# Optimization experiments

Hardware: AMD Instinct MI355X
Metric: run time of the kernel (lower is better)

## Reference

```python
import math
import jax, jax.numpy as jnp
from jax import lax

D_MODEL = 1024
BATCH = 1
SEQ = 16384
DEPTH = 4

N_MIXERS = 4
RMS_EPS = 1e-6
D_FF = ((8 * D_MODEL // 3 + 255) // 256) * 256
DA_HEAD_DIM = 64
DA_HEADS = D_MODEL // (2 * DA_HEAD_DIM)
DA_QBLOCK = 128
RT_HEADS = 4
RT_KEY_DIM = D_MODEL // RT_HEADS
RT_VAL_DIM = 2 * RT_KEY_DIM
RT_CHUNK = 128
SG_WIDTH = 3 * D_MODEL
SG_GROUPS = 8
SG_CHUNK = 128
LRU_WIDTH = ((4 * D_MODEL // 3 + 255) // 256) * 256
LRU_BLOCK = 128
LRU_BLOCKS = LRU_WIDTH // LRU_BLOCK
CONV_WIDTH = 4
RG_C = 8.0


def _rms(x, gain):
    x32 = x.astype(jnp.float32)
    y = x32 * lax.rsqrt(jnp.mean(x32 * x32, axis=-1, keepdims=True) + RMS_EPS)
    return (y * gain.astype(jnp.float32)).astype(x.dtype)


def _swiglu(xn, w_in, w_out):
    a, b = jnp.split(xn @ w_in, 2, axis=-1)
    return (jax.nn.silu(a) * b) @ w_out


def _lambda_init(layer_idx):
    return 0.8 - 0.6 * math.exp(-0.3 * layer_idx)


def _diff_attention(xn, w_in, q_gain, k_gain, lam, subln, w_out, lam_init):
    B, T, _ = xn.shape
    H, Dh = DA_HEADS, DA_HEAD_DIM
    q, k, v = jnp.split(xn @ w_in, 3, axis=-1)
    q = _rms(q.reshape(B, T, H, 2, Dh), q_gain) * (Dh ** -0.5)
    k = _rms(k.reshape(B, T, H, 2, Dh), k_gain)
    q = q.transpose(0, 2, 3, 1, 4)
    k = k.transpose(0, 2, 3, 1, 4)
    v = v.reshape(B, T, H, 2 * Dh).transpose(0, 2, 1, 3)
    lam32 = lam.astype(jnp.float32)
    lmbda = (jnp.exp(jnp.sum(lam32[0] * lam32[1])) - jnp.exp(jnp.sum(lam32[2] * lam32[3]))
             + lam_init)
    slopes = 2.0 ** (-8.0 * jnp.arange(1, H + 1, dtype=jnp.float32) / H)
    nb = T // DA_QBLOCK
    q_blocks = q.reshape(B, H, 2, nb, DA_QBLOCK, Dh).transpose(3, 0, 1, 2, 4, 5)
    key_pos = jnp.arange(T)

    def block(args):
        qb, n = args
        q_pos = n * DA_QBLOCK + jnp.arange(DA_QBLOCK)
        s = jnp.einsum('bhmqd,bhmkd->bhmqk', qb, k, preferred_element_type=jnp.float32)
        dist = (q_pos[:, None] - key_pos[None, :]).astype(jnp.float32)
        bias = jnp.where(dist >= 0, -slopes[:, None, None] * dist, -jnp.inf)
        p = jax.nn.softmax(s + bias[None, :, None], axis=-1)
        a = p[:, :, 0] - lmbda * p[:, :, 1]
        return jnp.einsum('bhqk,bhkd->bhqd', a.astype(v.dtype), v)

    o = lax.map(block, (q_blocks, jnp.arange(nb)))
    o = o.transpose(1, 0, 3, 2, 4).reshape(B, T, H, 2 * Dh)
    o = _rms(o, subln) * (1.0 - lam_init)
    return o.reshape(B, T, H * 2 * Dh).astype(xn.dtype) @ w_out


def _retention(xn, w_in, subln, w_out):
    B, T, _ = xn.shape
    H, Dk, Dv, C = RT_HEADS, RT_KEY_DIM, RT_VAL_DIM, RT_CHUNK
    nc = T // C
    proj = xn @ w_in
    q, k, v, g = jnp.split(proj, [H * Dk, 2 * H * Dk, 2 * H * Dk + H * Dv], axis=-1)

    def to_chunks(t, d):
        t = t.astype(jnp.float32).reshape(B, T, H, d).transpose(0, 2, 1, 3)
        return t.reshape(B, H, nc, C, d).transpose(2, 0, 1, 3, 4)

    qc = to_chunks(q, Dk)
    kc = to_chunks(k, Dk) * (Dk ** -0.5)
    vc = to_chunks(v, Dv)
    gamma = 1.0 - 2.0 ** (-5.0 - jnp.arange(H, dtype=jnp.float32))
    log_g = jnp.log(gamma)
    idx = jnp.arange(C, dtype=jnp.float32)
    diff = idx[:, None] - idx[None, :]
    decay_intra = jnp.where(diff >= 0, jnp.exp(jnp.maximum(diff, 0.0) * log_g[:, None, None]), 0.0)
    xi = jnp.exp((idx + 1.0) * log_g[:, None])
    zeta = jnp.exp((C - 1.0 - idx) * log_g[:, None])
    g_chunk = jnp.exp(C * log_g)

    def step(R, inp):
        qq, kk, vv = inp
        att = jnp.einsum('bhqd,bhkd->bhqk', qq, kk) * decay_intra
        o = (jnp.einsum('bhqk,bhkv->bhqv', att, vv)
             + jnp.einsum('bhqd,bhdv->bhqv', qq, R) * xi[:, :, None])
        R = g_chunk[:, None, None] * R + jnp.einsum('bhkd,bhkv->bhdv', kk * zeta[:, :, None], vv)
        return R, o

    R0 = jnp.zeros((B, H, Dk, Dv), jnp.float32)
    _, o = lax.scan(step, R0, (qc, kc, vc))
    o = o.transpose(1, 0, 3, 2, 4).reshape(B, T, H, Dv)
    o = _rms(o, subln).reshape(B, T, H * Dv)
    return (jax.nn.silu(g.astype(jnp.float32)) * o).astype(xn.dtype) @ w_out


def _spatial_gating(xn, w_in, v_gain, w_s, b_s, w_out):
    B, T, _ = xn.shape
    C, G = SG_CHUNK, SG_GROUPS
    nc = T // C
    z = jax.nn.gelu(xn @ w_in)
    u, v = jnp.split(z, 2, axis=-1)
    v = _rms(v, v_gain).reshape(B, nc, C, G, SG_WIDTH // G)
    ws = w_s * jnp.tril(jnp.ones((C, C), w_s.dtype))
    mixed = jnp.einsum('gts,bnsgc->bntgc', ws, v) + jnp.transpose(b_s)[None, None, :, :, None]
    return (u * mixed.reshape(B, T, SG_WIDTH)) @ w_out


def _rglru_block(xn, w_in, conv_w, conv_b, w_a, b_a, w_x, b_x, lam, w_out):
    B, T, _ = xn.shape
    gate_br, xb = jnp.split(xn @ w_in, 2, axis=-1)
    gate = jax.nn.gelu(gate_br)
    xb = lax.conv_general_dilated(
        xb, conv_w[:, None, :].astype(xb.dtype), window_strides=(1,),
        padding=[(CONV_WIDTH - 1, 0)], dimension_numbers=('NWC', 'WIO', 'NWC'),
        feature_group_count=LRU_WIDTH) + conv_b
    xb = xb.astype(jnp.float32)
    xblk = xb.reshape(B, T, LRU_BLOCKS, LRU_BLOCK)
    r = jax.nn.sigmoid(jnp.einsum('btnc,ncd->btnd', xblk, w_a.astype(jnp.float32))
                       .reshape(B, T, LRU_WIDTH) + b_a)
    i = jax.nn.sigmoid(jnp.einsum('btnc,ncd->btnd', xblk, w_x.astype(jnp.float32))
                       .reshape(B, T, LRU_WIDTH) + b_x)
    log_a = -RG_C * r * jax.nn.softplus(-lam.astype(jnp.float32))
    a = jnp.exp(log_a)
    b = jnp.sqrt(jnp.maximum(-jnp.expm1(2.0 * log_a), 1e-12)) * (i * xb)

    def combine(c1, c2):
        a1, b1 = c1
        a2, b2 = c2
        return a1 * a2, a2 * b1 + b2

    _, h = lax.associative_scan(combine, (a, b), axis=1)
    return (h * gate.astype(jnp.float32)).astype(xn.dtype) @ w_out


def setup_inputs(seed: int = 0) -> dict:
    key = jax.random.key(seed)
    keys = iter(jax.random.split(key, 40))
    f32 = jnp.float32

    def nrm(shape, scale):
        return scale * jax.random.normal(next(keys), shape, f32)

    def gain(shape):
        return 1.0 + 0.02 * jax.random.normal(next(keys), shape, f32)

    na, nr, ns, nl = [len(range(m, DEPTH, N_MIXERS)) for m in range(N_MIXERS)]
    D = D_MODEL
    da_width = DA_HEADS * 2 * DA_HEAD_DIM
    rt_in = 2 * RT_HEADS * RT_KEY_DIM + 2 * RT_HEADS * RT_VAL_DIM
    inp = {}
    inp['x'] = jax.random.normal(next(keys), (BATCH, SEQ, D), f32)
    inp['ffn1_norm'] = gain((DEPTH, D))
    inp['ffn1_w_in'] = nrm((DEPTH, D, 2 * D_FF), D ** -0.5)
    inp['ffn1_w_out'] = nrm((DEPTH, D_FF, D), D_FF ** -0.5)
    inp['mix_norm'] = gain((DEPTH, D))
    inp['ffn2_norm'] = gain((DEPTH, D))
    inp['ffn2_w_in'] = nrm((DEPTH, D, 2 * D_FF), D ** -0.5)
    inp['ffn2_w_out'] = nrm((DEPTH, D_FF, D), D_FF ** -0.5)
    inp['da_w_in'] = nrm((na, D, 3 * da_width), D ** -0.5)
    inp['da_q_gain'] = gain((na, DA_HEAD_DIM))
    inp['da_k_gain'] = gain((na, DA_HEAD_DIM))
    inp['da_lambda'] = nrm((na, 4, DA_HEAD_DIM), 0.1)
    inp['da_subln'] = gain((na, 2 * DA_HEAD_DIM))
    inp['da_w_out'] = nrm((na, da_width, D), da_width ** -0.5)
    inp['rt_w_in'] = nrm((nr, D, rt_in), D ** -0.5)
    inp['rt_subln'] = gain((nr, RT_HEADS, RT_VAL_DIM))
    inp['rt_w_out'] = nrm((nr, RT_HEADS * RT_VAL_DIM, D), (RT_HEADS * RT_VAL_DIM) ** -0.5)
    inp['sg_w_in'] = nrm((ns, D, 2 * SG_WIDTH), D ** -0.5)
    inp['sg_v_gain'] = gain((ns, SG_WIDTH))
    inp['sg_w_s'] = nrm((ns, SG_GROUPS, SG_CHUNK, SG_CHUNK), SG_CHUNK ** -0.5)
    inp['sg_b_s'] = 1.0 + nrm((ns, SG_GROUPS, SG_CHUNK), 0.1)
    inp['sg_w_out'] = nrm((ns, SG_WIDTH, D), SG_WIDTH ** -0.5)
    inp['lr_w_in'] = nrm((nl, D, 2 * LRU_WIDTH), D ** -0.5)
    inp['lr_conv_w'] = nrm((nl, CONV_WIDTH, LRU_WIDTH), CONV_WIDTH ** -0.5)
    inp['lr_conv_b'] = nrm((nl, LRU_WIDTH), 0.01)
    inp['lr_w_a'] = nrm((nl, LRU_BLOCKS, LRU_BLOCK, LRU_BLOCK), LRU_BLOCK ** -0.5)
    inp['lr_b_a'] = nrm((nl, LRU_WIDTH), 0.01)
    inp['lr_w_x'] = nrm((nl, LRU_BLOCKS, LRU_BLOCK, LRU_BLOCK), LRU_BLOCK ** -0.5)
    inp['lr_b_x'] = nrm((nl, LRU_WIDTH), 0.01)
    a0 = jax.random.uniform(next(keys), (nl, LRU_WIDTH), f32, 0.9, 0.999)
    s = a0 ** (1.0 / RG_C)
    inp['lr_lambda'] = jnp.log(s) - jnp.log1p(-s)
    inp['lr_w_out'] = nrm((nl, LRU_WIDTH, D), LRU_WIDTH ** -0.5)
    return inp


def reference(x, ffn1_norm, ffn1_w_in, ffn1_w_out, mix_norm, ffn2_norm, ffn2_w_in, ffn2_w_out,
              da_w_in, da_q_gain, da_k_gain, da_lambda, da_subln, da_w_out,
              rt_w_in, rt_subln, rt_w_out,
              sg_w_in, sg_v_gain, sg_w_s, sg_b_s, sg_w_out,
              lr_w_in, lr_conv_w, lr_conv_b, lr_w_a, lr_b_a, lr_w_x, lr_b_x, lr_lambda, lr_w_out):
    for i in range(DEPTH):
        kind = i % N_MIXERS
        j = i // N_MIXERS
        h = x + 0.5 * _swiglu(_rms(x, ffn1_norm[i]), ffn1_w_in[i], ffn1_w_out[i])
        xn = _rms(h, mix_norm[i])
        if kind == 0:
            m = _diff_attention(xn, da_w_in[j], da_q_gain[j], da_k_gain[j], da_lambda[j],
                                da_subln[j], da_w_out[j], _lambda_init(i))
        elif kind == 1:
            m = _retention(xn, rt_w_in[j], rt_subln[j], rt_w_out[j])
        elif kind == 2:
            m = _spatial_gating(xn, sg_w_in[j], sg_v_gain[j], sg_w_s[j], sg_b_s[j], sg_w_out[j])
        else:
            m = _rglru_block(xn, lr_w_in[j], lr_conv_w[j], lr_conv_b[j], lr_w_a[j], lr_b_a[j],
                             lr_w_x[j], lr_b_x[j], lr_lambda[j], lr_w_out[j])
        h = h + m.astype(h.dtype)
        x = h + 0.5 * _swiglu(_rms(h, ffn2_norm[i]), ffn2_w_in[i], ffn2_w_out[i])
    return x
```

## Files before the change

### kernel.hip

```cpp
#include <hip/hip_runtime.h>
#include <hip/hip_cooperative_groups.h>
#include <cstdio>
#include <cstdint>
namespace cg = cooperative_groups;
namespace pg8 {
#define PG8_LAS __attribute__((address_space(3)))
typedef unsigned short bf16_t;
typedef short bf16x8 __attribute__((ext_vector_type(8)));
typedef float f32x4 __attribute__((ext_vector_type(4)));
typedef unsigned u32x4 __attribute__((ext_vector_type(4)));
constexpr int BM = 256, BK = 64, HALF = 128, HTB = HALF * BK * 2  , STAGE_BYTES = 8 * HTB, NXCD = 8, WGM = 8;

__host__ __device__ __forceinline__ int lds_byte(int r, int c) { const int st = (r >> 4) * 2 + (c >> 5), rr = r & 15, cc = c & 31, ob = rr * 64 + cc * 2; return st * 1024 + (ob ^ (((ob >> 9) & 1) << 5)); }
__host__ __device__ __forceinline__ void stage_rc(int b, int& R, int& C) { const int st = b / 1024, sb = b % 1024, swz = sb ^ (((sb >> 9) & 1) << 5); R = (st >> 1) * 16 + swz / 64; C = (st & 1) * 32 + (swz % 64) / 2; }
__host__ __device__ __forceinline__ int perm32(int rho) { const int n = rho >> 4, i = rho & 15; return 8 * (i >> 2) + 4 * n + (i & 3); }

struct Unit { int pm, pn, slot; };
struct Gemm { const bf16_t* A; const bf16_t* Bt; int M, N, K; };

struct StaticOrder {
    int nM, nN, nwg, G, c;
    __host__ __device__ void init(int M, int N, int G_, int c_) { nM = M / BM; nN = N / BM; nwg = nM * nN; G = G_; c = c_; }
    __host__ __device__ bool next(int i, Unit& u) const {
        const long L = (long)i * G + c; if (L >= nwg) return false;
        int wgid = (int)L; { const int q = nwg / NXCD, r = nwg % NXCD, xcd = wgid % NXCD, off = wgid / NXCD; wgid = (xcd < r ? xcd * (q + 1) : r * (q + 1) + (xcd - r) * q) + off; }
        const int nig = WGM * nN, gid = wgid / nig, fm = gid * WGM, gsz = (nM - fm) < WGM ? (nM - fm) : WGM;
        u.pm = fm + ((wgid % nig) % gsz); u.pn = (wgid % nig) / gsz; u.slot = i; return true;
    }
    __device__ __forceinline__ void a_ready(const Unit&) const {}
    __device__ __forceinline__ void done(const Unit&) const {}
};
__device__ __forceinline__ unsigned cvt_pk_bf16(float lo, float hi) { unsigned r; asm volatile("v_cvt_pk_bf16_f32 %0, %1, %2" : "=v"(r) : "v"(lo), "v"(hi)); return r; }
typedef float f32x2 __attribute__((ext_vector_type(2)));
__device__ __forceinline__ f32x2 gelu_pk(f32x2 v) {
    const f32x2 av = __builtin_elementwise_abs(v), d = av * 0.2316418882f + 1.0f;
    f32x2 t; t.x = __builtin_amdgcn_rcpf(d.x); t.y = __builtin_amdgcn_rcpf(d.y);
    f32x2 q = t * 0.5307027145f + (-0.7265760135f); q = q * t + 0.7107068705f; q = q * t + (-0.142248368f); q = q * t + 0.127414796f; q = q * t;
    const f32x2 s = (v * v) * (-0.72134752044f);
    f32x2 e; e.x = __builtin_amdgcn_exp2f(s.x); e.y = __builtin_amdgcn_exp2f(s.y);
    const f32x2 m = v * (q * e), r = v - m;
    f32x2 o; o.x = v.x < 0.f ? m.x : r.x; o.y = v.y < 0.f ? m.y : r.y; return o;
}
constexpr float RMS_EPS = 1e-6f;
constexpr float LOG2E = 1.4426950408889634f;
typedef unsigned u32x2 __attribute__((ext_vector_type(2)));
__device__ __forceinline__ float fast_sigmoid(float y) { return __builtin_amdgcn_rcpf(1.0f + __builtin_amdgcn_exp2f(-y * LOG2E)); }
__device__ __forceinline__ float silu_f(float x) { return x * fast_sigmoid(x); }
__device__ __forceinline__ float gelu_tanh_f(float x) { return x * fast_sigmoid(1.5957691216057308f * (x + 0.044715f * x * x * x)); }
__device__ __forceinline__ float row_sumsq16(const float* p16) { const f32x4* p = (const f32x4*)p16; const f32x4 a = p[0], b = p[1], c = p[2], d = p[3];
    return (((a[0] + a[1]) + (a[2] + a[3])) + ((b[0] + b[1]) + (b[2] + b[3]))) + (((c[0] + c[1]) + (c[2] + c[3])) + ((d[0] + d[1]) + (d[2] + d[3]))); }
constexpr int RSTD_OFF = 131072;
template <class Sched> __device__ __forceinline__ void rstd_table(PG8_LAS unsigned char* lds, const float* stat, const Sched& S, int tid) {
    if (tid < 256) {
        f32x4 v[8][4]; int nu = 0; Unit u;
#pragma unroll
        for (int i = 0; i < 8; ++i) { if (S.next(i, u)) { const f32x4* p = (const f32x4*)(stat + (size_t)(u.pm * BM + tid) * 16); v[i][0] = p[0]; v[i][1] = p[1]; v[i][2] = p[2]; v[i][3] = p[3]; nu = i + 1; }
            else { v[i][0] = v[i][1] = v[i][2] = v[i][3] = (f32x4){0.f, 0.f, 0.f, 0.f}; } }
#pragma unroll
        for (int i = 0; i < 8; ++i) if (i < nu) { const f32x4 a = v[i][0], b = v[i][1], c = v[i][2], d = v[i][3];
            const float s = (((a[0] + a[1]) + (a[2] + a[3])) + ((b[0] + b[1]) + (b[2] + b[3]))) + (((c[0] + c[1]) + (c[2] + c[3])) + ((d[0] + d[1]) + (d[2] + d[3])));
            ((PG8_LAS float*)(lds + RSTD_OFF))[i * 256 + tid] = __builtin_amdgcn_rsqf(s * (1.0f / 1024.0f) + RMS_EPS); }
        for (int i = 8; S.next(i, u); ++i) ((PG8_LAS float*)(lds + RSTD_OFF))[i * 256 + tid] = __builtin_amdgcn_rsqf(row_sumsq16(stat + (size_t)(u.pm * BM + tid) * 16) * (1.0f / 1024.0f) + RMS_EPS);
    }
    __syncthreads();
}
__device__ __forceinline__ void load_rstd(const PG8_LAS float* tab, const Unit& u, int wr, int fr, float (&rs)[2][4]) {
#pragma unroll
    for (int ai = 0; ai < 2; ++ai)
#pragma unroll
        for (int m = 0; m < 4; ++m) rs[ai][m] = tab[u.slot * 256 + ai * HALF + wr * 64 + m * 16 + fr];
}
struct EpiSwiGLU {
    static constexpr bool PERM = true, AFTER_DRAIN = false;
    bf16_t* H; const PG8_LAS float* tab;
    __device__ __forceinline__ void operator()(const f32x4 (&acc)[2][2][4][2], const Unit& u, int wr, int wc, int fr, int fq) const {
        const int row0 = u.pm * BM + wr * 64 + fr, col0 = u.pn * HALF + wc * 32 + 8 * fq;
        float rs[2][4]; load_rstd(tab, u, wr, fr, rs);
#pragma unroll
        for (int ai = 0; ai < 2; ++ai)
#pragma unroll
            for (int m = 0; m < 4; ++m) { const float r = rs[ai][m]; float h[8];
#pragma unroll
                for (int n = 0; n < 2; ++n)
#pragma unroll
                    for (int e = 0; e < 4; ++e) { const float a = acc[ai][0][m][n][e] * r, b = acc[ai][1][m][n][e] * r; h[4 * n + e] = silu_f(a) * b; }
                u32x4 w; w.x = cvt_pk_bf16(h[0], h[1]); w.y = cvt_pk_bf16(h[2], h[3]); w.z = cvt_pk_bf16(h[4], h[5]); w.w = cvt_pk_bf16(h[6], h[7]);
                *(u32x4*)(H + (size_t)(row0 + ai * HALF + m * 16) * 2816 + col0) = w; }
    }
};
struct EpiRes {
    static constexpr bool PERM = false, AFTER_DRAIN = false;
    float* out; bf16_t* xb; float* stat; float alpha; int fin;
    __device__ __forceinline__ void operator()(const f32x4 (&acc)[2][2][4][2], const Unit& u, int wr, int wc, int fr, int fq) const {
        const int row0 = u.pm * BM + wr * 64 + fr, col0 = u.pn * BM + wc * 32 + 4 * fq;
#pragma unroll
        for (int ai = 0; ai < 2; ++ai)
#pragma unroll
            for (int m = 0; m < 4; ++m) { const int row = row0 + ai * HALF + m * 16; const size_t off = (size_t)row * 1024 + col0; float ss = 0.f;
                u32x2 bs[2][2];
#pragma unroll
                for (int bj = 0; bj < 2; ++bj)
#pragma unroll
                    for (int n = 0; n < 2; ++n) bs[bj][n] = *(const u32x2*)(xb + off + bj * HALF + n * 16);
#pragma unroll
                for (int bj = 0; bj < 2; ++bj)
#pragma unroll
                    for (int n = 0; n < 2; ++n) { f32x4 o; o[0] = __uint_as_float(bs[bj][n].x << 16); o[1] = __uint_as_float(bs[bj][n].x & 0xffff0000u); o[2] = __uint_as_float(bs[bj][n].y << 16); o[3] = __uint_as_float(bs[bj][n].y & 0xffff0000u);
                        o = o + acc[ai][bj][m][n] * alpha; ss += (o[0] * o[0] + o[1] * o[1]) + (o[2] * o[2] + o[3] * o[3]);
                        if (fin) *(f32x4*)(out + off + bj * HALF + n * 16) = o;
                        else { u32x2 w; w.x = cvt_pk_bf16(o[0], o[1]); w.y = cvt_pk_bf16(o[2], o[3]); *(u32x2*)(xb + off + bj * HALF + n * 16) = w; } }
                ss += __shfl_xor(ss, 16); ss += __shfl_xor(ss, 32);
                if (fq == 0) stat[(size_t)row * 16 + u.pn * 4 + wc] = ss; }
    }
};
template <int MODE> struct EpiRoute {
    static constexpr bool PERM = true, AFTER_DRAIN = false;
    bf16_t *d0, *d1, *d2, *d3; const PG8_LAS float* tab; float* stat2; const float *g0, *g1;
    __device__ __forceinline__ void operator()(const f32x4 (&acc)[2][2][4][2], const Unit& u, int wr, int wc, int fr, int fq) const {
        const int row0 = u.pm * BM + wr * 64 + fr; const int pn = u.pn;
        float rs[2][4]; load_rstd(tab, u, wr, fr, rs);
        if (MODE == 0 && pn < 8) {
            const bool isq = pn < 4; bf16_t* dst = isq ? d0 : d1; const float* gp = isq ? g0 : g1; const float sc = isq ? 0.125f * LOG2E : 1.0f;
            f32x4 gv[2][2];
#pragma unroll
            for (int bj = 0; bj < 2; ++bj)
#pragma unroll
                for (int n = 0; n < 2; ++n) gv[bj][n] = *(const f32x4*)(gp + 32 * bj + 8 * fq + 4 * n);
            const int colb = 256 * (pn & 3) + 64 * wc + 8 * fq;
#pragma unroll
            for (int ai = 0; ai < 2; ++ai)
#pragma unroll
                for (int m = 0; m < 4; ++m) { const float r = rs[ai][m]; f32x4 v[2][2]; float ss = 0.f;
#pragma unroll
                    for (int bj = 0; bj < 2; ++bj)
#pragma unroll
                        for (int n = 0; n < 2; ++n) { v[bj][n] = acc[ai][bj][m][n] * r; ss += (v[bj][n][0] * v[bj][n][0] + v[bj][n][1] * v[bj][n][1]) + (v[bj][n][2] * v[bj][n][2] + v[bj][n][3] * v[bj][n][3]); }
                    ss += __shfl_xor(ss, 16); ss += __shfl_xor(ss, 32);
                    const float nr = __builtin_amdgcn_rsqf(ss * (1.0f / 64.0f) + RMS_EPS) * sc;
                    bf16_t* rowp = dst + (size_t)(row0 + ai * HALF + m * 16) * 1024 + colb;
#pragma unroll
                    for (int bj = 0; bj < 2; ++bj) { const f32x4 a = v[bj][0] * gv[bj][0] * nr, b = v[bj][1] * gv[bj][1] * nr;
                        u32x4 w; w.x = cvt_pk_bf16(a[0], a[1]); w.y = cvt_pk_bf16(a[2], a[3]); w.z = cvt_pk_bf16(b[0], b[1]); w.w = cvt_pk_bf16(b[2], b[3]);
                        *(u32x4*)(rowp + 32 * bj) = w; } }
            return;
        }
        bf16_t* dst; int pitch, tile; int act = 0; float sc = 1.0f; bool sq = false;
        if (MODE == 0) { dst = d2; pitch = 1024; tile = pn - 8; }
        else if (MODE == 1) { if (pn < 4) { dst = d0; pitch = 1024; tile = pn; } else if (pn < 8) { dst = d1; pitch = 1024; tile = pn - 4; sc = 0.0625f; } else if (pn < 16) { dst = d2; pitch = 2048; tile = pn - 8; } else { dst = d3; pitch = 2048; tile = pn - 16; act = 1; } }
        else if (MODE == 2) { act = 2; pitch = 3072; if (pn < 12) { dst = d0; tile = pn; } else { dst = d1; tile = pn - 12; sq = true; } }
        else { dst = d0; pitch = 3072; tile = pn; }
        const int colb = 256 * tile + 32 * wc + 8 * fq;
#pragma unroll
        for (int ai = 0; ai < 2; ++ai)
#pragma unroll
            for (int m = 0; m < 4; ++m) { const int row = row0 + ai * HALF + m * 16; const float r = rs[ai][m] * sc; float ss = 0.f;
                bf16_t* rowp = dst + (size_t)row * pitch + colb;
#pragma unroll
                for (int bj = 0; bj < 2; ++bj) { float h[8];
#pragma unroll
                    for (int n = 0; n < 2; ++n)
#pragma unroll
                        for (int e = 0; e < 4; ++e) { float x = acc[ai][bj][m][n][e] * r; if (MODE == 1) { if (act == 1) x = silu_f(x); } if (MODE == 2) { x = gelu_tanh_f(x); ss += x * x; } h[4 * n + e] = x; }
                    u32x4 w; w.x = cvt_pk_bf16(h[0], h[1]); w.y = cvt_pk_bf16(h[2], h[3]); w.z = cvt_pk_bf16(h[4], h[5]); w.w = cvt_pk_bf16(h[6], h[7]);
                    *(u32x4*)(rowp + bj * HALF) = w; }
                if (MODE == 2) { ss += __shfl_xor(ss, 16); ss += __shfl_xor(ss, 32); if (sq && fq == 0) stat2[(size_t)row * 48 + tile * 4 + wc] = ss; } }
    }
};
template <class Epi, class Sched, bool ALIGN_EPI = false, bool SP2 = false>
__device__ __forceinline__ void gemm_phase(PG8_LAS unsigned char* lds, const Gemm g, const Sched& S, const Epi& E) {
    int tid_o = threadIdx.x; asm volatile("" : "+v"(tid_o)); const int tid = tid_o, wid = __builtin_amdgcn_readfirstlane(tid >> 6), lane = tid & 63, wr = wid >> 2, wc = wid & 3, fr = lane & 15, fq = lane >> 4;
    const int K = g.K, nt = K / BK;
    unsigned voffA[2], voffB[2];
#pragma unroll
    for (int i = 0; i < 2; ++i) { int R, C; stage_rc(tid * 16 + i * 8192, R, C); const int Rb = Epi::PERM ? ((R & ~31) + perm32(R & 31)) : R;
        voffA[i] = (unsigned)(R * K + C) * 2u; voffB[i] = (unsigned)(Rb * K + C) * 2u; }
    const size_t kstep = (size_t)(BK * 2);
    const size_t hstep = (size_t)HALF * K * 2;
    const size_t tstep = 2 * hstep;
    const unsigned ldsw = (unsigned)wid * 1024u;
    const int aoff = lds_byte(wr * 64 + fr, fq * 8), boff = lds_byte(wc * 32 + fr, fq * 8);
#define PG8_SA(b, h) (((b) * 2 + (h)) * HTB)
#define PG8_SB(b, h) ((4 + (b) * 2 + (h)) * HTB)
#define PG8_STAGE(bufoff, gbase, voff) do { _Pragma("unroll") for (int _i = 0; _i < 2; ++_i) \
        __builtin_amdgcn_global_load_lds((const unsigned*)((const char*)(gbase) + (voff)[_i]), (PG8_LAS unsigned*)(lds + (bufoff) + ldsw + _i * 8192), 16, 0, 0); } while (0)
#define PG8_LDA(dst, b, h) do { _Pragma("unroll") for (int m = 0; m < 4; ++m) _Pragma("unroll") for (int k = 0; k < 2; ++k) dst[m][k] = *(const PG8_LAS bf16x8*)(lds + PG8_SA(b, h) + aoff + m * 2048 + k * 1024); } while (0)
#define PG8_LDB(dst, b, h) do { _Pragma("unroll") for (int n = 0; n < 2; ++n) _Pragma("unroll") for (int k = 0; k < 2; ++k) dst[n][k] = *(const PG8_LAS bf16x8*)(lds + PG8_SB(b, h) + boff + n * 2048 + k * 1024); } while (0)
#define PG8_MMA(ai, bj, At, Bt) do { __builtin_amdgcn_s_setprio(1); _Pragma("unroll") for (int m = 0; m < 4; ++m) _Pragma("unroll") for (int n = 0; n < 2; ++n) _Pragma("unroll") for (int k = 0; k < 2; ++k) \
        acc[ai][bj][m][n] = __builtin_amdgcn_mfma_f32_16x16x32_bf16(Bt[n][k], At[m][k], acc[ai][bj][m][n], 0, 0, 0); __builtin_amdgcn_s_setprio(0); } while (0)
#define PG8_WAIT_V(n) asm volatile("s_waitcnt vmcnt(" #n ")" ::: "memory")
#define PG8_WAIT_L(n) asm volatile("s_waitcnt lgkmcnt(" #n ")" ::: "memory")
#define PG8_BAR __builtin_amdgcn_s_barrier()
#define PG8_SCHED __builtin_amdgcn_sched_barrier(0)
    Unit cur, nxt; int ui = 0;
    if (!S.next(0, cur)) return;
    f32x4 acc[2][2][4][2];
#pragma unroll
    for (int a = 0; a < 2; ++a)
#pragma unroll
        for (int b = 0; b < 2; ++b)
#pragma unroll
            for (int m = 0; m < 4; ++m)
#pragma unroll
                for (int n = 0; n < 2; ++n) acc[a][b][m][n] = (f32x4){0.f, 0.f, 0.f, 0.f};
    bf16x8 At[4][2], B0[2][2], B1[2][2];
    const char* cA = (const char*)g.A + (size_t)cur.pm * tstep; const char* cB = (const char*)g.Bt + (size_t)cur.pn * tstep;
    S.a_ready(cur);
    if constexpr (SP2) {
        PG8_STAGE(PG8_SB(0, 0), cB, voffB); PG8_STAGE(PG8_SB(0, 1), cB + hstep, voffB); PG8_STAGE(PG8_SA(0, 0), cA, voffA); PG8_STAGE(PG8_SA(0, 1), cA + hstep, voffA);
        if (wr == 1) PG8_BAR;
        PG8_WAIT_V(2); PG8_BAR;
        PG8_STAGE(PG8_SB(1, 0), cB + kstep, voffB); PG8_STAGE(PG8_SA(1, 0), cA + kstep, voffA); PG8_STAGE(PG8_SB(1, 1), cB + hstep + kstep, voffB);
        PG8_WAIT_V(6); PG8_BAR;
    } else {
        PG8_STAGE(PG8_SB(0, 0), cB, voffB); PG8_STAGE(PG8_SA(0, 0), cA, voffA); PG8_STAGE(PG8_SB(0, 1), cB + hstep, voffB); PG8_STAGE(PG8_SA(0, 1), cA + hstep, voffA);
        if (wr == 1) PG8_BAR;
        PG8_WAIT_V(4); PG8_BAR;
        PG8_STAGE(PG8_SB(1, 0), cB + kstep, voffB); PG8_STAGE(PG8_SA(1, 0), cA + kstep, voffA); PG8_STAGE(PG8_SB(1, 1), cB + hstep + kstep, voffB);
        PG8_WAIT_V(6); PG8_BAR;
    }
    for (;;) {
        const bool has_next = S.next(ui + 1, nxt);
        const char* nA = has_next ? (const char*)g.A + (size_t)nxt.pm * tstep : cA; const char* nB = has_next ? (const char*)g.Bt + (size_t)nxt.pn * tstep : cB;
        for (int t = 0; t < nt; t += 2) {
            const bool last = (t == nt - 2);
            const char* a1 = cA + (size_t)(t + 1) * kstep;
            const char* a2 = last ? nA : cA + (size_t)(t + 2) * kstep; const char* b2 = last ? nB : cB + (size_t)(t + 2) * kstep;
            const char* a3 = a2 + kstep; const char* b3 = b2 + kstep;
            if (last && has_next) S.a_ready(nxt);
            if constexpr (SP2) {
            PG8_LDB(B0, 0, 0); PG8_LDB(B1, 0, 1); PG8_SCHED; PG8_LDA(At, 0, 0); PG8_STAGE(PG8_SA(1, 1), a1 + hstep, voffA);
            PG8_WAIT_V(8); PG8_WAIT_L(0); PG8_BAR; PG8_MMA(0, 0, At, B0); PG8_MMA(0, 1, At, B1); PG8_BAR; PG8_SCHED;
            PG8_LDA(At, 0, 1); PG8_STAGE(PG8_SB(0, 0), b2, voffB); PG8_STAGE(PG8_SB(0, 1), b2 + hstep, voffB); PG8_STAGE(PG8_SA(0, 0), a2, voffA);
            PG8_WAIT_V(8); PG8_WAIT_L(0); PG8_BAR; PG8_MMA(1, 0, At, B0); PG8_MMA(1, 1, At, B1); PG8_BAR; PG8_SCHED;
            PG8_LDB(B0, 1, 0); PG8_LDB(B1, 1, 1); PG8_SCHED; PG8_LDA(At, 1, 0); PG8_STAGE(PG8_SA(0, 1), a2 + hstep, voffA);
            PG8_WAIT_V(8); PG8_WAIT_L(0); PG8_BAR; PG8_MMA(0, 0, At, B0); PG8_MMA(0, 1, At, B1); PG8_BAR; PG8_SCHED;
            PG8_LDA(At, 1, 1); PG8_STAGE(PG8_SB(1, 0), b3, voffB); PG8_STAGE(PG8_SB(1, 1), b3 + hstep, voffB); PG8_STAGE(PG8_SA(1, 0), a3, voffA);
            PG8_WAIT_V(8); PG8_WAIT_L(0); PG8_BAR; PG8_MMA(1, 0, At, B0); PG8_MMA(1, 1, At, B1); PG8_BAR; PG8_SCHED;
            } else {
            PG8_LDB(B0, 0, 0); PG8_SCHED; PG8_LDA(At, 0, 0); PG8_STAGE(PG8_SA(1, 1), a1 + hstep, voffA);
            PG8_WAIT_L(8); PG8_BAR; PG8_WAIT_L(0); PG8_MMA(0, 0, At, B0); PG8_BAR; PG8_SCHED;
            PG8_LDB(B1, 0, 1); PG8_STAGE(PG8_SB(0, 0), b2, voffB);
            PG8_BAR; PG8_WAIT_L(0); PG8_MMA(0, 1, At, B1); PG8_BAR;
            PG8_LDA(At, 0, 1); PG8_STAGE(PG8_SA(0, 0), a2, voffA);
            PG8_BAR; PG8_WAIT_L(0); PG8_MMA(1, 0, At, B0); PG8_BAR; PG8_SCHED;
            PG8_STAGE(PG8_SB(0, 1), b2 + hstep, voffB);
            PG8_WAIT_V(6); PG8_BAR; PG8_MMA(1, 1, At, B1); PG8_BAR;
            PG8_LDB(B0, 1, 0); PG8_SCHED; PG8_LDA(At, 1, 0); PG8_STAGE(PG8_SA(0, 1), a2 + hstep, voffA);
            PG8_WAIT_L(8); PG8_BAR; PG8_WAIT_L(0); PG8_MMA(0, 0, At, B0); PG8_BAR; PG8_SCHED;
            PG8_LDB(B1, 1, 1); PG8_STAGE(PG8_SB(1, 0), b3, voffB);
            PG8_BAR; PG8_WAIT_L(0); PG8_MMA(0, 1, At, B1); PG8_BAR;
            PG8_LDA(At, 1, 1); PG8_STAGE(PG8_SA(1, 0), a3, voffA);
            PG8_BAR; PG8_WAIT_L(0); PG8_MMA(1, 0, At, B0); PG8_BAR; PG8_SCHED;
            PG8_STAGE(PG8_SB(1, 1), b3 + hstep, voffB);
            PG8_WAIT_V(6); PG8_BAR; PG8_MMA(1, 1, At, B1); PG8_BAR;
            }
        }
        if constexpr (ALIGN_EPI) { if (wr == 0) PG8_BAR; }
        if constexpr (!Epi::AFTER_DRAIN) { E(acc, cur, wr, wc, fr, fq); S.done(cur); }
        if (!has_next) break;
#pragma unroll
        for (int a = 0; a < 2; ++a)
#pragma unroll
            for (int b = 0; b < 2; ++b)
#pragma unroll
                for (int m = 0; m < 4; ++m)
#pragma unroll
                    for (int n = 0; n < 2; ++n) acc[a][b][m][n] = (f32x4){0.f, 0.f, 0.f, 0.f};
        cur = nxt; cA = nA; cB = nB; ++ui;
        if constexpr (ALIGN_EPI) { if (wr == 1) PG8_BAR; }
    }
    PG8_WAIT_V(0);
    if constexpr (!ALIGN_EPI) { if (wr == 0) PG8_BAR; }
    PG8_BAR;
    if constexpr (Epi::AFTER_DRAIN) { E.fused(acc, cur, wr, wc, fr, fq, lds, wid, lane); S.done(cur); }
#undef PG8_SA
#undef PG8_SB
#undef PG8_STAGE
#undef PG8_LDA
#undef PG8_LDB
#undef PG8_MMA
#undef PG8_WAIT_V
#undef PG8_WAIT_L
#undef PG8_BAR
#undef PG8_SCHED
}
}
#include <hip/hip_bf16.h>
#include <cmath>
namespace attn_body {
using bf16=__hip_bfloat16;
using bf16x8=__attribute__((ext_vector_type(8)))short;
using s16x4=__attribute__((ext_vector_type(4)))short;
using f32x16=__attribute__((ext_vector_type(16)))float;
using u32x4=__attribute__((ext_vector_type(4)))unsigned;
constexpr int SEQ=16384,D=64,DM=1024;
constexpr int NW=8,QBLK=32,QB=QBLK*NW,KVBLK=64,NQB=SEQ/QB;
constexpr int ATTN_PITCH=DM, ATTN_UNIT_ROWS=QB;
__device__ __forceinline__ int crow(int r,int hi){return (r&3)+8*(r>>2)+4*hi;}
#define SBAR() __builtin_amdgcn_sched_barrier(0)
__device__ __forceinline__ void cmask(f32x16&p0,f32x16&p1,int jb,int qrel,int hi){
  const float NEG=-INFINITY; int kb=64*jb+4*hi;
  #pragma unroll
  for(int r=0;r<16;++r){int kv=kb+(r&3)+8*(r>>2); if(kv>qrel)p0[r]=NEG; if(kv+32>qrel)p1[r]=NEG;}
}

constexpr int NSLOT=3, SLOTB=8192;
constexpr int LDS_K=0, LDS_V=NSLOT*SLOTB, LDS_WS=2*NSLOT*SLOTB, LDS_OST=LDS_WS+NW*64*4, LDS_BYTES=LDS_OST+NW*4096;
constexpr float C2=0.125f*1.4426950408889634f;
__device__ __forceinline__ void glds16(const void*gsrc,unsigned lds_dst){unsigned keep;
  asm volatile("s_mov_b32 %0, m0\n\ts_mov_b32 m0, %2\n\ts_nop 0\n\tglobal_load_lds_dwordx4 %1, off\n\ts_mov_b32 m0, %0":"=&s"(keep):"v"(gsrc),"s"(lds_dst):"memory");}
__device__ __forceinline__ float max3f(float a,float b,float c){float r;asm("v_max3_f32 %0, %1, %2, %3":"=v"(r):"v"(a),"v"(b),"v"(c));return r;}
__device__ __forceinline__ float max2f(float a,float b){float r;asm("v_max_f32_e32 %0, %1, %2":"=v"(r):"v"(a),"v"(b));return r;}
__device__ __forceinline__ float fadd_s(float a,float b){float r;asm("v_add_f32_e32 %0, %1, %2":"=v"(r):"v"(a),"v"(b));return r;}
__device__ __forceinline__ float fsub_s(float a,float b){float r;asm("v_sub_f32_e32 %0, %1, %2":"=v"(r):"v"(a),"v"(b));return r;}
typedef float f32x2_t __attribute__((ext_vector_type(2))); typedef __bf16 bf16x2_t __attribute__((ext_vector_type(2)));
__device__ __forceinline__ unsigned cvtpk_s(float lo,float hi){f32x2_t v={lo,hi};bf16x2_t b=__builtin_convertvector(v,bf16x2_t);return __builtin_bit_cast(unsigned,b);}
#define WAIT_BAR(N) asm volatile("s_waitcnt vmcnt(" #N ") lgkmcnt(0)\n\ts_barrier":::"memory")

__device__ __forceinline__ void qkt(f32x16&p0,f32x16&p1,const char*Kslot,const bf16x8*qr,const f32x16&negm,int r32,int hi){
  const char*kb=Kslot+hi*1024+r32*16;
  #pragma unroll
  for(int d0=0;d0<4;++d0){
    const bf16x8 b0=*reinterpret_cast<const bf16x8*>(kb+d0*2048);
    const bf16x8 b1=*reinterpret_cast<const bf16x8*>(kb+d0*2048+512);
    if(d0==0){p0=__builtin_amdgcn_mfma_f32_32x32x16_bf16(b0,qr[0],negm,0,0,0);p1=__builtin_amdgcn_mfma_f32_32x32x16_bf16(b1,qr[0],negm,0,0,0);}
    else{p0=__builtin_amdgcn_mfma_f32_32x32x16_bf16(b0,qr[d0],p0,0,0,0);p1=__builtin_amdgcn_mfma_f32_32x32x16_bf16(b1,qr[d0],p1,0,0,0);}}
}
typedef __attribute__((address_space(3))) const char* lds_cptr;
typedef short v4i16_t __attribute__((ext_vector_type(4)));
__device__ __forceinline__ void kload8(bf16x8*kf,lds_cptr kp){
  kf[0]=*(const __attribute__((address_space(3))) bf16x8*)(kp);      kf[1]=*(const __attribute__((address_space(3))) bf16x8*)(kp+512);
  kf[2]=*(const __attribute__((address_space(3))) bf16x8*)(kp+2048); kf[3]=*(const __attribute__((address_space(3))) bf16x8*)(kp+2560);
  kf[4]=*(const __attribute__((address_space(3))) bf16x8*)(kp+4096); kf[5]=*(const __attribute__((address_space(3))) bf16x8*)(kp+4608);
  kf[6]=*(const __attribute__((address_space(3))) bf16x8*)(kp+6144); kf[7]=*(const __attribute__((address_space(3))) bf16x8*)(kp+6656);
}
__device__ __forceinline__ void kload2(bf16x8*kf,lds_cptr kp,int j){ kf[2*j]=*(const __attribute__((address_space(3))) bf16x8*)(kp+j*2048); kf[2*j+1]=*(const __attribute__((address_space(3))) bf16x8*)(kp+j*2048+512); }
__device__ __forceinline__ s16x4 vtr(lds_cptr p){ return __builtin_bit_cast(s16x4,__builtin_amdgcn_ds_read_tr16_b64_v4i16((__attribute__((address_space(3))) v4i16_t*)p)); }
__device__ __forceinline__ float rowmax(const f32x16&p0,const f32x16&p1){
  float a=max3f(p0[0],p0[1],p1[0]),b=max3f(p0[2],p0[3],p1[1]);a=max3f(a,p1[2],p1[3]);
  #pragma unroll
  for(int r=4;r<16;r+=4){a=max3f(a,p0[r],p0[r+1]);b=max3f(b,p0[r+2],p0[r+3]);a=max3f(a,p1[r],p1[r+1]);b=max3f(b,p1[r+2],p1[r+3]);}
  const float m=max2f(a,b);
  auto rr=__builtin_amdgcn_permlane32_swap(__float_as_uint(m),__float_as_uint(m),false,false);
  return max2f(__uint_as_float(rr[0]),__uint_as_float(rr[1]));
}
__device__ __forceinline__ void pv(f32x16*o,int vb,bf16x8 pa0,bf16x8 pa1,bf16x8 pa2,bf16x8 pa3){
  #pragma unroll
  for(int d0=0;d0<2;++d0){s16x4 lo[4],hi[4];
    #pragma unroll
    for(int ks=0;ks<4;++ks){
      asm volatile("ds_read_b64_tr_b16 %0,%1 offset:%c2":"=&v"(lo[ks]):"v"(vb),"i"(d0*4096+ks*1024):"memory");
      asm volatile("ds_read_b64_tr_b16 %0,%1 offset:%c2":"=&v"(hi[ks]):"v"(vb),"i"(d0*4096+ks*1024+512):"memory");}
    asm volatile("s_waitcnt lgkmcnt(0)":::"memory");SBAR();
    #define PK(k) (bf16x8){lo[k][0],lo[k][1],lo[k][2],lo[k][3],hi[k][0],hi[k][1],hi[k][2],hi[k][3]}
    o[d0]=__builtin_amdgcn_mfma_f32_32x32x16_bf16(pa0,PK(0),o[d0],0,0,0);
    o[d0]=__builtin_amdgcn_mfma_f32_32x32x16_bf16(pa1,PK(1),o[d0],0,0,0);
    o[d0]=__builtin_amdgcn_mfma_f32_32x32x16_bf16(pa2,PK(2),o[d0],0,0,0);
    o[d0]=__builtin_amdgcn_mfma_f32_32x32x16_bf16(pa3,PK(3),o[d0],0,0,0);
    #undef PK
  }
}

#ifndef ATTN_STORE16
#define ATTN_STORE16(p,v) (*(u32x4*)(p)=(v))
#endif
template<int THRL> __device__ __forceinline__ void attn_unit(int qb,int t0,float sl2,const bf16*Qh,const bf16*__restrict__ Kh0,const bf16*__restrict__ Vh0,bf16*Oh,char*shm){
  int tid_o=threadIdx.x; asm volatile("":"+v"(tid_o)); const int tid=tid_o,lane=tid&63,r32=lane&31,hi=lane>>5; const int wid=__builtin_amdgcn_readfirstlane(tid>>6);
  const int q0=qb*QB;
  const bf16*Qw=Qh+(long)(q0+wid*QBLK)*DM;
  const bf16*Kh=Kh0+(long)t0*KVBLK*DM,*Vh=Vh0+(long)t0*KVBLK*DM;
  const unsigned lds0=(unsigned)(uintptr_t)shm;
  float*wsf=(float*)(shm+LDS_WS)+wid*64;
  const bf16*ksrc=Kh+(long)lane*DM+wid*8;
  const bf16*vsrc=Vh+(long)(16*(wid&3)+(lane>>2))*DM+(wid>>2)*32+(lane&3)*8;
  const unsigned kdst=lds0+LDS_K+wid*1024, vdst=lds0+LDS_V+wid*1024;
  #define DMA_K(t,slot) glds16(ksrc+(long)(t)*KVBLK*DM,(unsigned)__builtin_amdgcn_readfirstlane(kdst+(slot)))
  #define DMA_V(t,slot) glds16(vsrc+(long)(t)*KVBLK*DM,(unsigned)__builtin_amdgcn_readfirstlane(vdst+(slot)))
  const int vb0=(int)(lds0+LDS_V)+((lane>>4)&1)*32+(lane&3)*8+(4*hi+((lane&15)>>2))*64;
  const char*Kbase=shm+LDS_K; bf16x8 kf[8];
  const lds_cptr shm3=(lds_cptr)shm; const lds_cptr kp0=shm3+LDS_K+hi*1024+r32*16; const lds_cptr vp0=shm3+LDS_V+((lane>>4)&1)*32+(lane&3)*8+(4*hi+((lane&15)>>2))*64;
  const int NT=(q0+QB)/KVBLK-t0;
  DMA_K(0,0);DMA_V(0,0);DMA_K(1,SLOTB);
  bf16x8 qr[4];
  #pragma unroll
  for(int d0=0;d0<4;++d0)qr[d0]=*reinterpret_cast<const bf16x8*>(&Qw[(long)r32*DM+d0*16+hi*8]);
  float mhat=0.f,l_reg=0.f;f32x16 o[2];o[0]=f32x16{};o[1]=f32x16{};f32x16 negm=f32x16{};asm volatile("":"+v"(negm));
  const int qrel=wid*QBLK+r32;
  const float sl32=32.f*sl2, sl64=64.f*sl2; const float bt0=sl2*(float)(64*t0+4*hi-(q0+qrel));
  #define CMASK(P0,P1,t) do{int jb_=(t)-(NT-4); if(jb_>=0)cmask(P0,P1,jb_,qrel,hi);}while(0)
  bool resc=false;
  #define START(P0,P1) do{ const float rm=rowmax(P0,P1); resc=false; \
    { const float dl=rm; mhat=fadd_s(mhat,dl); \
      _Pragma("unroll") for(int r=0;r<16;++r){P0[r]=fsub_s(P0[r],dl);P1[r]=fsub_s(P1[r],dl);} \
      _Pragma("unroll") for(int r=0;r<16;++r)negm[r]=(bt0+sl64-mhat)+sl2*(float)((r&3)+8*(r>>2)); asm volatile("":"+v"(negm)); } \
    _Pragma("unroll") for(int r=0;r<16;++r)P0[r]=__builtin_amdgcn_exp2f(P0[r]); }while(0)
  #define RESC() do{ if(resc){ asm volatile("s_waitcnt lgkmcnt(0)":::"memory"); \
      _Pragma("unroll") for(int d_=0;d_<2;++d_) _Pragma("unroll") for(int r=0;r<16;++r)o[d_][r]*=wsf[crow(r,hi)]; } }while(0)
  f32x16 pA0,pA1,pB0,pB1;
  int sl_prev=0,sl_cur=0,sl_next=SLOTB;
  #define ROT() do{sl_prev=sl_cur;sl_cur=sl_next;sl_next=(sl_next==(NSLOT-1)*SLOTB)?0:sl_next+SLOTB;}while(0)
  DMA_K(2,2*SLOTB);
  WAIT_BAR(3);
  qkt(pA0,pA1,Kbase,qr,negm,r32,hi);asm volatile("s_nop 15\n\ts_nop 7":"+v"(pA0),"+v"(pA1));
  _Pragma("unroll") for(int r=0;r<16;++r){const float bb=bt0+sl2*(float)((r&3)+8*(r>>2)); pA0[r]+=bb; pA1[r]+=bb+sl32;}
  CMASK(pA0,pA1,0);
  START(pA0,pA1);
  _Pragma("unroll") for(int r=0;r<16;++r)pA1[r]=__builtin_amdgcn_exp2f(pA1[r]);
  WAIT_BAR(0);
  DMA_K(3,0);DMA_V(1,SLOTB);
  ROT();
  kload8(kf,kp0+sl_cur);
  WAIT_BAR(2);
  s16x4 vlo[8],vhi[8]; u32x4 pw0,pw1,pw2,pw3;
  #define PKW(P,B) cvtpk_s(P[B],P[B+1])
  #define PAF(k) __builtin_bit_cast(bf16x8,pw##k)
  #define VFR(i) (bf16x8){vlo[i][0],vlo[i][1],vlo[i][2],vlo[i][3],vhi[i][0],vhi[i][1],vhi[i][2],vhi[i][3]}
  #define PIN(x) asm volatile("":"+v"(x))
  #define MX3(a,b,c) __builtin_fmaxf(__builtin_fmaxf((a),(b)),(c))
  #define GAPA(MF,A0,A1,A2,A3,W0,W1,PW) do{ MF; sacc+=A0; sacc+=A1; sacc+=A2; sacc+=A3; PIN(sacc); W0; W1; PIN(PW); SBAR(); }while(0)
  #define EX(v) __builtin_amdgcn_exp2f(v)
  #define GAPB(MF,X,B) do{ MF; X[B]=EX(X[B]); X[B+1]=EX(X[B+1]); X[B+2]=EX(X[B+2]); X[B+3]=EX(X[B+3]); PIN(X); SBAR(); }while(0)
  #define VRD(i) do{ vlo[i]=vtr(vp_+(((i)>>2)*4096+((i)&3)*1024)); vhi[i]=vtr(vp_+(((i)>>2)*4096+((i)&3)*1024+512)); }while(0)
  #define KRD(G,j) do{ if(G){ kload2(kf,kp0+sl_next,j); SBAR(); } }while(0)
  #define STEP(C0,C1,P0,P1,t,GK,GV,GL) do{ SBAR(); \
    const lds_cptr vp_=vp0+sl_prev; \
    VRD(0); SBAR(); float sacc=(P0[0]+P0[1]); \
    GAPA(C0=__builtin_amdgcn_mfma_f32_32x32x16_bf16(kf[0],qr[0],negm,0,0,0), P0[2],P0[3],P0[4],P0[5],     pw0[0]=PKW(P0,0), pw0[1]=PKW(P0,2), pw0); \
    VRD(4); SBAR(); GAPA(C1=__builtin_amdgcn_mfma_f32_32x32x16_bf16(kf[1],qr[0],negm,0,0,0), P0[6],P0[7],P0[8],P0[9],     pw0[2]=PKW(P0,4), pw0[3]=PKW(P0,6), pw0); \
    VRD(1); SBAR(); GAPA(C0=__builtin_amdgcn_mfma_f32_32x32x16_bf16(kf[2],qr[1],C0,0,0,0),   P0[10],P0[11],P0[12],P0[13], pw1[0]=PKW(P0,8), pw1[1]=PKW(P0,10), pw1); \
    VRD(5); SBAR(); GAPA(C1=__builtin_amdgcn_mfma_f32_32x32x16_bf16(kf[3],qr[1],C1,0,0,0),   P0[14],P0[15],P1[0],P1[1],   pw1[2]=PKW(P0,12),pw1[3]=PKW(P0,14), pw1); \
    VRD(2); SBAR(); GAPA(C0=__builtin_amdgcn_mfma_f32_32x32x16_bf16(kf[4],qr[2],C0,0,0,0),   P1[2],P1[3],P1[4],P1[5],     pw2[0]=PKW(P1,0), pw2[1]=PKW(P1,2), pw2); \
    VRD(6); SBAR(); GAPA(C1=__builtin_amdgcn_mfma_f32_32x32x16_bf16(kf[5],qr[2],C1,0,0,0),   P1[6],P1[7],P1[8],P1[9],     pw2[2]=PKW(P1,4), pw2[3]=PKW(P1,6), pw2); \
    VRD(3); SBAR(); GAPA(C0=__builtin_amdgcn_mfma_f32_32x32x16_bf16(kf[6],qr[3],C0,0,0,0),   P1[10],P1[11],P1[12],P1[13], pw3[0]=PKW(P1,8), pw3[1]=PKW(P1,10), pw3); \
    VRD(7); SBAR(); GAPA(C1=__builtin_amdgcn_mfma_f32_32x32x16_bf16(kf[7],qr[3],C1,0,0,0),   P1[14],P1[15],0.f,0.f,       pw3[2]=PKW(P1,12),pw3[3]=PKW(P1,14), pw3); \
    l_reg+=sacc; \
    if(GK){DMA_K((t)+3,sl_cur);} if(GV){DMA_V((t)+1,sl_next);} \
    _Pragma("unroll") for(int r=0;r<16;++r){C1[r]+=sl32; negm[r]+=sl64;} \
    CMASK(C0,C1,t); \
    { float a=MX3(C0[0],C0[1],C1[0]),b=MX3(C0[2],C0[3],C1[1]); a=MX3(a,C1[2],C1[3]); \
      _Pragma("unroll") for(int r=4;r<16;r+=4){a=MX3(a,C0[r],C0[r+1]);b=MX3(b,C0[r+2],C0[r+3]);a=MX3(a,C1[r],C1[r+1]);b=MX3(b,C1[r+2],C1[r+3]);} \
      float rm=__builtin_fmaxf(a,b); { auto rr=__builtin_amdgcn_permlane32_swap(__float_as_uint(rm),__float_as_uint(rm),false,false); rm=__builtin_fmaxf(__uint_as_float(rr[0]),__uint_as_float(rr[1])); } \
      resc=false; \
      if(__builtin_expect(__any(rm>(float)THRL),0)){ const float dl=__builtin_fmaxf(rm,0.f); mhat+=dl; \
        _Pragma("unroll") for(int r=0;r<16;++r){C0[r]-=dl;C1[r]-=dl;} \
        _Pragma("unroll") for(int r=0;r<16;++r)negm[r]-=dl; asm volatile("":"+v"(negm)); \
        const float f=__builtin_amdgcn_exp2f(-dl); l_reg*=f; if(hi==0)wsf[r32]=f; resc=true; } } \
    SBAR(); \
    GAPB(o[0]=__builtin_amdgcn_mfma_f32_32x32x16_bf16(PAF(0),VFR(0),o[0],0,0,0), C0,0); \
    GAPB(o[1]=__builtin_amdgcn_mfma_f32_32x32x16_bf16(PAF(0),VFR(4),o[1],0,0,0), C0,4); \
    KRD(GL,0); GAPB(o[0]=__builtin_amdgcn_mfma_f32_32x32x16_bf16(PAF(1),VFR(1),o[0],0,0,0), C0,8); \
    KRD(GL,1); GAPB(o[1]=__builtin_amdgcn_mfma_f32_32x32x16_bf16(PAF(1),VFR(5),o[1],0,0,0), C0,12); \
    KRD(GL,2); GAPB(o[0]=__builtin_amdgcn_mfma_f32_32x32x16_bf16(PAF(2),VFR(2),o[0],0,0,0), C1,0); \
    KRD(GL,3); GAPB(o[1]=__builtin_amdgcn_mfma_f32_32x32x16_bf16(PAF(2),VFR(6),o[1],0,0,0), C1,4); \
    GAPB(o[0]=__builtin_amdgcn_mfma_f32_32x32x16_bf16(PAF(3),VFR(3),o[0],0,0,0), C1,8); \
    GAPB(o[1]=__builtin_amdgcn_mfma_f32_32x32x16_bf16(PAF(3),VFR(7),o[1],0,0,0), C1,12); \
    }while(0)
  int t=1;
  #undef CMASK
  #define CMASK(P0,P1,t) do{}while(0)
  for(;t+5<NT;t+=2){
    STEP(pB0,pB1,pA0,pA1,t,true,true,true);     WAIT_BAR(2); RESC(); ROT();
    STEP(pA0,pA1,pB0,pB1,t+1,true,true,true);   WAIT_BAR(2); RESC(); ROT();
  }
  #undef CMASK
  #define CMASK(P0,P1,t) do{int jb_=(t)-(NT-4); if(jb_>=0)cmask(P0,P1,jb_,qrel,hi);}while(0)
  #define ENDW(tt) do{ if((tt)+3<NT){WAIT_BAR(2);} else if((tt)+2<NT){WAIT_BAR(1);} else {WAIT_BAR(0);} }while(0)
  for(;t+1<NT;t+=2){
    STEP(pB0,pB1,pA0,pA1,t,(t+3<NT),(t+1<NT),(t+1<NT));       ENDW(t);   RESC(); ROT();
    STEP(pA0,pA1,pB0,pB1,t+1,(t+4<NT),(t+2<NT),(t+2<NT));     ENDW(t+1); RESC(); ROT();
  }
  STEP(pB0,pB1,pA0,pA1,NT-1,false,false,false); RESC();
  { float sacc=pB0[0]+pB0[1]; _Pragma("unroll") for(int r=2;r<16;++r)sacc+=pB0[r]; _Pragma("unroll") for(int r=0;r<16;++r)sacc+=pB1[r]; l_reg+=sacc;
    pw0=(u32x4){PKW(pB0,0),PKW(pB0,2),PKW(pB0,4),PKW(pB0,6)};pw1=(u32x4){PKW(pB0,8),PKW(pB0,10),PKW(pB0,12),PKW(pB0,14)};pw2=(u32x4){PKW(pB1,0),PKW(pB1,2),PKW(pB1,4),PKW(pB1,6)};pw3=(u32x4){PKW(pB1,8),PKW(pB1,10),PKW(pB1,12),PKW(pB1,14)};
    SBAR(); pv(o,vb0+sl_cur,PAF(0),PAF(1),PAF(2),PAF(3)); }
  #undef PKW
  #undef PAF
  #undef VFR
  #undef PIN
  #undef MX3
  #undef GAPA
  #undef GAPB
  #undef EX
  #undef VRD
  #undef KRD
  #undef STEP
  #undef ENDW
  {auto rr=__builtin_amdgcn_permlane32_swap(__float_as_uint(l_reg),__float_as_uint(l_reg),false,false);l_reg=__uint_as_float(rr[0])+__uint_as_float(rr[1]);}
  if(hi==0)wsf[32+r32]=l_reg;asm volatile("s_waitcnt lgkmcnt(0)":::"memory");
  float rli[16];
  #pragma unroll
  for(int r=0;r<16;++r)rli[r]=__builtin_amdgcn_rcpf(wsf[32+crow(r,hi)]);
  bf16*Ow=Oh+(long)(q0+wid*QBLK)*DM;
  { bf16*stg=(bf16*)(shm+LDS_OST)+wid*2048;
    #pragma unroll
    for(int r=0;r<16;++r){const int orow=crow(r,hi);
      #pragma unroll
      for(int d0=0;d0<2;++d0)stg[orow*64+d0*32+r32]=__float2bfloat16(o[d0][r]*rli[r]);}
    asm volatile("s_waitcnt lgkmcnt(0)":::"memory");
    #pragma unroll
    for(int i=0;i<4;++i){const int row=i*8+(lane>>3),ch=lane&7; const u32x4 v=*(const u32x4*)(stg+row*64+ch*8); ATTN_STORE16(Ow+(long)row*DM+ch*8,v);} }
  asm volatile("s_waitcnt lgkmcnt(0)\n\ts_barrier":::"memory");
  #undef DMA_K
  #undef DMA_V
  #undef CMASK
  #undef START
  #undef RESC
  #undef ROT
}
constexpr int ATTN_LDS_BYTES=LDS_BYTES;
#undef SBAR
#undef WAIT_BAR
}
#define LAS __attribute__((address_space(3)))
#define DI __device__ __forceinline__
typedef unsigned short bfu;
typedef short bf16x8 __attribute__((ext_vector_type(8)));
typedef float f32x4 __attribute__((ext_vector_type(4)));
typedef unsigned u32x4 __attribute__((ext_vector_type(4)));
typedef unsigned u32x2 __attribute__((ext_vector_type(2)));
constexpr int T = 16384, D = 1024, FF = 2816;
constexpr float EPS = 1e-6f, LOG2E = 1.4426950408889634f;
constexpr size_t MiB = 1u << 20;
constexpr size_t WS_CTL = 8 * MiB;
constexpr size_t WS_STAT = 0, WS_SGSTAT = 1 * MiB, WS_RTSS = 4 * MiB, WS_LRAGG = 5 * MiB, WS_XB = 16 * MiB;
constexpr size_t WS_W1IN = 48 * MiB, WS_W1OUT = 59 * MiB, WS_W2IN = 65 * MiB, WS_W2OUT = 76 * MiB, WS_WMIN = 82 * MiB, WS_WMOUT = 94 * MiB, WS_WAX = 100 * MiB;
constexpr size_t WS_ACT = 104 * MiB, WS_SR = 296 * MiB, WS_END = 424 * MiB;
constexpr int LDS_BYTES = 160 * 1024;

DI float bf2f(unsigned h) { return __uint_as_float(h << 16); }
DI unsigned f2bf(float f) { unsigned u = __float_as_uint(f); return (u + 0x7fffu + ((u >> 16) & 1u)) >> 16; }
DI unsigned pk2(float lo, float hi) { return f2bf(lo) | (f2bf(hi) << 16); }
DI float sigmoidf_(float y) { return __builtin_amdgcn_rcpf(1.0f + __builtin_amdgcn_exp2f(-y * LOG2E)); }
DI float gelu_tanh(float x) { return x * sigmoidf_(1.5957691216057308f * (x + 0.044715f * x * x * x)); }
DI float wave_sum(float v) {
#pragma unroll
    for (int o = 1; o < 64; o <<= 1) v += __shfl_xor(v, o);
    return v;
}
#define LDS_WAIT() asm volatile("s_waitcnt lgkmcnt(0)" ::: "memory")

struct CvItem { const float* src; const float* gain; bfu* dst; int K, N, k0, gmask; float gsc; };
DI void cv_make(CvItem& o, int item, const float* W, int K, int N, bfu* WT, int MAP, const float* gain, int gmask, float gsc) {
    const int nblk = N / 32, kb = item / nblk, nb = item % nblk; const int drow0 = 32 * nb; int scol0 = drow0;
    if (MAP == 1) { const int pn = drow0 >> 8, bj = (drow0 >> 7) & 1, j0 = drow0 & 127; scol0 = bj * (N / 2) + 128 * pn + j0; }
    if (MAP == 2 && drow0 < 2048) { const int pn = drow0 >> 8, bj = (drow0 >> 7) & 1, wc = (drow0 >> 5) & 3; scol0 = 256 * pn + 64 * wc + 32 * bj; }
    o.src = W + (size_t)(64 * kb) * N + scol0; o.gain = gain; o.dst = WT + (size_t)drow0 * K + 64 * kb; o.K = K; o.N = N; o.k0 = 64 * kb; o.gmask = gmask; o.gsc = gsc;
}
DI void cv_load(const CvItem& it, f32x4 (&v)[8], float (&g)[8], int lane) {
#pragma unroll
    for (int i = 0; i < 8; ++i) { const int r = 8 * i + (lane >> 3); v[i] = *(const f32x4*)(it.src + (size_t)r * it.N + 4 * (lane & 7)); g[i] = it.gain ? it.gain[(it.k0 + r) & it.gmask] * it.gsc : 1.0f; }
}
DI void cv_store(const CvItem& it, const f32x4 (&v)[8], const float (&g)[8], LAS float* scr, int lane) {
#pragma unroll
    for (int i = 0; i < 8; ++i) { const int r = 8 * i + (lane >> 3); LAS float* p = scr + r * 33 + 4 * (lane & 7); p[0] = v[i][0] * g[i]; p[1] = v[i][1] * g[i]; p[2] = v[i][2] * g[i]; p[3] = v[i][3] * g[i]; }
    LDS_WAIT(); asm volatile("" ::: "memory");
    const int c = lane & 7;
#pragma unroll
    for (int j = 0; j < 4; ++j) { const int n = (lane >> 3) + 8 * j; const LAS float* s = scr + (8 * c) * 33 + n;
        u32x4 o; o.x = pk2(s[0 * 33], s[1 * 33]); o.y = pk2(s[2 * 33], s[3 * 33]); o.z = pk2(s[4 * 33], s[5 * 33]); o.w = pk2(s[6 * 33], s[7 * 33]);
        *(u32x4*)(it.dst + (size_t)n * it.K + 8 * c) = o; }
    LDS_WAIT(); asm volatile("" ::: "memory");
}
template <int MT, int NT> DI void wave_mma(f32x4 (&acc)[MT][NT], const LAS bfu* A, int lda, const LAS bfu* B, int ldb, int K, int fr, int fq) {
    for (int k0 = 0; k0 < K; k0 += 32) {
        bf16x8 a[MT];
#pragma unroll
        for (int mi = 0; mi < MT; ++mi) a[mi] = *(const LAS bf16x8*)(A + (16 * mi + fr) * lda + k0 + 8 * fq);
#pragma unroll
        for (int ni = 0; ni < NT; ++ni) { const bf16x8 b = *(const LAS bf16x8*)(B + (16 * ni + fr) * ldb + k0 + 8 * fq);
#pragma unroll
            for (int mi = 0; mi < MT; ++mi) acc[mi][ni] = __builtin_amdgcn_mfma_f32_16x16x32_bf16(a[mi], b, acc[mi][ni], 0, 0, 0); }
    }
}
#define LDS_BARRIER() asm volatile("s_waitcnt lgkmcnt(0)\n\ts_barrier" ::: "memory")
template <int NIT> DI void rows_load(u32x4 (&v)[NIT], const bfu* src, size_t gp, int C8, int tid) {
#pragma unroll
    for (int k = 0; k < NIT; ++k) { const int i = tid + 512 * k, r = i / C8, c = i - r * C8; v[k] = *(const u32x4*)(src + (size_t)r * gp + c * 8); }
}
template <int NIT> DI void rows_store(LAS bfu* dst, int LS, const u32x4 (&v)[NIT], int C8, int tid) {
#pragma unroll
    for (int k = 0; k < NIT; ++k) { const int i = tid + 512 * k, r = i / C8, c = i - r * C8; *(LAS u32x4*)(dst + r * LS + c * 8) = v[k]; }
}
template <int NIT> DI void T_load(u32x4 (&v)[NIT], const bfu* src, size_t gp, int R, int tid) {
#pragma unroll
    for (int k = 0; k < NIT; ++k) { const int i = tid + 512 * k, r = i & (R - 1), c8 = i / R; v[k] = *(const u32x4*)(src + (size_t)r * gp + c8 * 8); }
}
template <int NIT> DI void T_store(LAS bfu* dst, int LS, const u32x4 (&v)[NIT], int R, int tid, bool zeta, float lg) {
#pragma unroll
    for (int k = 0; k < NIT; ++k) { const int i = tid + 512 * k, r = i & (R - 1), c8 = i / R;
        const float z = zeta ? __builtin_amdgcn_exp2f(lg * (float)(R - 1 - r)) : 1.0f;
#pragma unroll
        for (int j = 0; j < 4; ++j) { const unsigned w = v[k][j]; float lo = bf2f(w & 0xffffu), hi = bf2f(w >> 16);
            if (zeta) { lo *= z; hi *= z; dst[(c8 * 8 + 2 * j) * LS + r] = (bfu)f2bf(lo); dst[(c8 * 8 + 2 * j + 1) * LS + r] = (bfu)f2bf(hi); }
            else { dst[(c8 * 8 + 2 * j) * LS + r] = (bfu)(w & 0xffffu); dst[(c8 * 8 + 2 * j + 1) * LS + r] = (bfu)(w >> 16); } } }
}
template <int NIT> DI void stage_rows(LAS bfu* dst, int LS, const bfu* src, size_t gp, int C8, int tid) { u32x4 v[NIT]; rows_load<NIT>(v, src, gp, C8, tid); rows_store<NIT>(dst, LS, v, C8, tid); }
template <int NIT> DI void stage_T(LAS bfu* dst, int LS, const bfu* src, size_t gp, int R, int tid, bool zeta, float lg) { u32x4 v[NIT]; T_load<NIT>(v, src, gp, R, tid); T_store<NIT>(dst, LS, v, R, tid, zeta, lg); }
DI void rt_state_phase(LAS unsigned char* lds, int bx, int G, const bfu* Kb, const bfu* Vb, bfu* SR, int tid) {
    asm volatile("" : "+v"(tid));
    const int w = tid >> 6, lane = tid & 63, fr = lane & 15, fq = lane >> 4;
    LAS bfu* sKT = (LAS bfu*)lds; LAS bfu* sVT = (LAS bfu*)(lds + 69632);
    int unit = bx; if (unit >= 512) return;
    u32x4 pk[8], pv[4];
    T_load<8>(pk, Kb + (size_t)(128 * (unit >> 2)) * 1024 + 256 * (unit & 3), 1024, 128, tid);
    T_load<4>(pv, Vb + (size_t)(128 * (unit >> 2)) * 2048 + 512 * (unit & 3), 2048, 128, tid);
    for (; unit < 512; unit += G) {
        const int c = unit >> 2, h = unit & 3; const float lg = __log2f(1.0f - exp2f(-5.0f - (float)h));
        T_store<8>(sKT, 136, pk, 128, tid, true, lg);
        for (int dvs = 0; dvs < 4; ++dvs) {
            T_store<4>(sVT, 136, pv, 128, tid, false, 0.f);
            if (dvs < 3) T_load<4>(pv, Vb + (size_t)(128 * c) * 2048 + 512 * h + 128 * (dvs + 1), 2048, 128, tid);
            else if (unit + G < 512) { const int nu = unit + G; T_load<4>(pv, Vb + (size_t)(128 * (nu >> 2)) * 2048 + 512 * (nu & 3), 2048, 128, tid); T_load<8>(pk, Kb + (size_t)(128 * (nu >> 2)) * 1024 + 256 * (nu & 3), 1024, 128, tid); }
            LDS_BARRIER();
            f32x4 acc[2][8];
#pragma unroll
            for (int mi = 0; mi < 2; ++mi)
#pragma unroll
                for (int ni = 0; ni < 8; ++ni) acc[mi][ni] = (f32x4){0.f, 0.f, 0.f, 0.f};
            wave_mma<2, 8>(acc, sKT + (32 * w) * 136, 136, sVT, 136, 128, fr, fq);
            bfu* dst = SR + (size_t)unit * 131072;
#pragma unroll
            for (int mi = 0; mi < 2; ++mi)
#pragma unroll
                for (int ni = 0; ni < 8; ++ni) { u32x2 o; o.x = pk2(acc[mi][ni][0], acc[mi][ni][1]); o.y = pk2(acc[mi][ni][2], acc[mi][ni][3]);
                    *(u32x2*)(dst + (size_t)(128 * dvs + 16 * ni + fr) * 256 + 32 * w + 16 * mi + 4 * fq) = o; }
            LDS_BARRIER();
        }
    }
}
DI void rt_scan(bfu* SR, int gtid, int gthreads) {
    asm volatile("" : "+v"(gtid));
    for (int e4 = gtid; e4 < 131072; e4 += gthreads) {
        const int h = e4 >> 15; const size_t idx = (size_t)(e4 & 32767) * 4;
        const float g = exp2f(128.0f * __log2f(1.0f - exp2f(-5.0f - (float)h)));
        float r0 = 0.f, r1 = 0.f, r2 = 0.f, r3 = 0.f;
        for (int cb = 0; cb < 128; cb += 16) {
            u32x2 v[16];
#pragma unroll
            for (int k = 0; k < 16; ++k) v[k] = *(const u32x2*)(SR + (size_t)((cb + k) * 4 + h) * 131072 + idx);
#pragma unroll
            for (int k = 0; k < 16; ++k) { u32x2 o; o.x = pk2(r0, r1); o.y = pk2(r2, r3); *(u32x2*)(SR + (size_t)((cb + k) * 4 + h) * 131072 + idx) = o;
                r0 = g * r0 + bf2f(v[k].x & 0xffffu); r1 = g * r1 + bf2f(v[k].x >> 16); r2 = g * r2 + bf2f(v[k].y & 0xffffu); r3 = g * r3 + bf2f(v[k].y >> 16); }
        }
    }
}
DI void rt_chunk_unit(LAS unsigned char* lds, int unit, const bfu* Qb, const bfu* Kb, const bfu* Vb, bfu* Ob, const bfu* Gb, const bfu* SR, int tid) {
    asm volatile("" : "+v"(tid));
    const int c = unit >> 2, h = unit & 3, w = tid >> 6, lane = tid & 63, fr = lane & 15, fq = lane >> 4;
    const float lg = __log2f(1.0f - exp2f(-5.0f - (float)h));
    LAS bfu* sQ = (LAS bfu*)lds; LAS bfu* sK = (LAS bfu*)(lds + 67584); LAS bfu* sAtt = sK; LAS bfu* sVT = (LAS bfu*)(lds + 102400); LAS bfu* sR = (LAS bfu*)(lds + 119808);
    stage_rows<8>(sQ, 264, Qb + (size_t)(128 * c) * 1024 + 256 * h, 1024, 32, tid);
    stage_rows<8>(sK, 264, Kb + (size_t)(128 * c) * 1024 + 256 * h, 1024, 32, tid);
    __syncthreads();
    { f32x4 a[1][8];
#pragma unroll
      for (int ni = 0; ni < 8; ++ni) a[0][ni] = (f32x4){0.f, 0.f, 0.f, 0.f};
      wave_mma<1, 8>(a, sQ + (16 * w) * 264, 264, sK, 264, 256, fr, fq);
      __syncthreads();
#pragma unroll
      for (int ni = 0; ni < 8; ++ni)
#pragma unroll
          for (int j = 0; j < 4; ++j) { const int t = 16 * w + 4 * fq + j, s = 16 * ni + fr; const float v = (t >= s) ? a[0][ni][j] * __builtin_amdgcn_exp2f(lg * (float)(t - s)) : 0.f; sAtt[t * 136 + s] = (bfu)f2bf(v); }
    }
    float ss[4] = {0.f, 0.f, 0.f, 0.f}, xi[4];
#pragma unroll
    for (int j = 0; j < 4; ++j) xi[j] = __builtin_amdgcn_exp2f(lg * (float)(16 * w + 4 * fq + j + 1));
    u32x4 pv[2], pr[4];
    T_load<2>(pv, Vb + (size_t)(128 * c) * 2048 + 512 * h, 2048, 128, tid);
    rows_load<4>(pr, SR + (size_t)unit * 131072, 256, 32, tid);
    for (int sl = 0; sl < 8; ++sl) {
        T_store<2>(sVT, 136, pv, 128, tid, false, 0.f);
        rows_store<4>(sR, 264, pr, 32, tid);
        if (sl < 7) { T_load<2>(pv, Vb + (size_t)(128 * c) * 2048 + 512 * h + 64 * (sl + 1), 2048, 128, tid); rows_load<4>(pr, SR + (size_t)unit * 131072 + (size_t)(64 * (sl + 1)) * 256, 256, 32, tid); }
        LDS_BARRIER();
        f32x4 o[1][4];
#pragma unroll
        for (int ni = 0; ni < 4; ++ni) o[0][ni] = (f32x4){0.f, 0.f, 0.f, 0.f};
        wave_mma<1, 4>(o, sQ + (16 * w) * 264, 264, sR, 264, 256, fr, fq);
#pragma unroll
        for (int ni = 0; ni < 4; ++ni)
#pragma unroll
            for (int j = 0; j < 4; ++j) o[0][ni][j] *= xi[j];
        wave_mma<1, 4>(o, sAtt + (16 * w) * 136, 136, sVT, 136, 128, fr, fq);
#pragma unroll
        for (int ni = 0; ni < 4; ++ni)
#pragma unroll
            for (int j = 0; j < 4; ++j) { const float v = o[0][ni][j]; ss[j] += v * v; Ob[(size_t)(128 * c + 16 * w + 4 * fq + j) * 2048 + 512 * h + 64 * sl + 16 * ni + fr] = (bfu)f2bf(v); }
        LDS_BARRIER();
    }
    LAS float* sSS = (LAS float*)(lds + 67584);
#pragma unroll
    for (int j = 0; j < 4; ++j) { float s = ss[j]; s += __shfl_xor(s, 1); s += __shfl_xor(s, 2); s += __shfl_xor(s, 4); s += __shfl_xor(s, 8);
        if (fr == 0) sSS[16 * w + 4 * fq + j] = __builtin_amdgcn_rsqf(s * (1.0f / 512.0f) + EPS); }
    __syncthreads();
#pragma unroll
    for (int hb = 0; hb < 2; ++hb) { u32x4 ov[8], gv[8];
#pragma unroll
        for (int k = 0; k < 8; ++k) { const int i = tid + 512 * (8 * hb + k), t = i >> 6, c8 = i & 63; const size_t off = (size_t)(128 * c + t) * 2048 + 512 * h + 8 * c8; ov[k] = *(const u32x4*)(Ob + off); gv[k] = *(const u32x4*)(Gb + off); }
#pragma unroll
        for (int k = 0; k < 8; ++k) { const int i = tid + 512 * (8 * hb + k), t = i >> 6, c8 = i & 63; const size_t off = (size_t)(128 * c + t) * 2048 + 512 * h + 8 * c8; const float rstd = sSS[t]; u32x4 r;
#pragma unroll
            for (int j = 0; j < 4; ++j) r[j] = pk2(bf2f(ov[k][j] & 0xffffu) * rstd * bf2f(gv[k][j] & 0xffffu), bf2f(ov[k][j] >> 16) * rstd * bf2f(gv[k][j] >> 16));
            *(u32x4*)(Ob + off) = r; } }
    __syncthreads();
}
DI void rt_gate(bfu* Vb, const bfu* Gb, const float* RTSS, int gtid, int gthreads) {
    asm volatile("" : "+v"(gtid));
    for (int i = gtid; i < T * 256; i += gthreads) { const int t = i >> 8, col = (i & 255) * 8, h = col >> 9;
        const float rstd = __builtin_amdgcn_rsqf(RTSS[t * 4 + h] * (1.0f / 512.0f) + EPS);
        const u32x4 o = *(const u32x4*)(Vb + (size_t)t * 2048 + col), g = *(const u32x4*)(Gb + (size_t)t * 2048 + col); u32x4 r;
#pragma unroll
        for (int j = 0; j < 4; ++j) r[j] = pk2(bf2f(o[j] & 0xffffu) * rstd * bf2f(g[j] & 0xffffu), bf2f(o[j] >> 16) * rstd * bf2f(g[j] >> 16));
        *(u32x4*)(Vb + (size_t)t * 2048 + col) = r; }
}
DI void sg_unit(LAS unsigned char* lds, int unit, const bfu* Ub, bfu* Uo, const bfu* Vb, const float* SGSTAT, const float* w_s, const float* b_s, const float* v_gain, int tid) {
    asm volatile("" : "+v"(tid));
    const int n = unit >> 3, g = unit & 7, w = tid >> 6, lane = tid & 63, fr = lane & 15, fq = lane >> 4;
    LAS bfu* sW = (LAS bfu*)lds; LAS bfu* sVT = (LAS bfu*)(lds + 34816); LAS float* sRstd = (LAS float*)(lds + 139264); LAS bfu* sM = sVT;
    if (tid < 128) { const f32x4* p = (const f32x4*)(SGSTAT + (size_t)(128 * n + tid) * 48); float s = 0.f;
#pragma unroll
        for (int k = 0; k < 12; ++k) { const f32x4 v = p[k]; s += (v[0] + v[1]) + (v[2] + v[3]); }
        sRstd[tid] = __builtin_amdgcn_rsqf(s * (1.0f / 3072.0f) + EPS); }
    stage_T<12>(sVT, 136, Vb + (size_t)(128 * n) * 3072 + 384 * g, 3072, 128, tid, false, 0.f);
    { f32x4 wv[8];
#pragma unroll
      for (int k = 0; k < 8; ++k) wv[k] = *(const f32x4*)(w_s + (size_t)g * 16384 + 4 * (tid + 512 * k));
      __syncthreads();
#pragma unroll
      for (int k = 0; k < 8; ++k) { const int i = 4 * (tid + 512 * k), t = i >> 7, s = i & 127; u32x2 o;
          const float a0 = (s <= t) ? wv[k][0] * sRstd[s] : 0.f, a1 = (s + 1 <= t) ? wv[k][1] * sRstd[s + 1] : 0.f, a2 = (s + 2 <= t) ? wv[k][2] * sRstd[s + 2] : 0.f, a3 = (s + 3 <= t) ? wv[k][3] * sRstd[s + 3] : 0.f;
          o.x = pk2(a0, a1); o.y = pk2(a2, a3); *(LAS u32x2*)(sW + t * 136 + s) = o; } }
    __syncthreads();
    u32x4 uv[12];
#pragma unroll
    for (int k = 0; k < 12; ++k) { const int i = tid + 512 * k, t = i / 48, c8 = i - t * 48; uv[k] = *(const u32x4*)(Ub + (size_t)(128 * n + t) * 3072 + 384 * g + 8 * c8); }
    f32x4 acc[1][24];
#pragma unroll
    for (int ni = 0; ni < 24; ++ni) acc[0][ni] = (f32x4){0.f, 0.f, 0.f, 0.f};
    wave_mma<1, 24>(acc, sW + (16 * w) * 136, 136, sVT, 136, 128, fr, fq);
    float bs[4];
#pragma unroll
    for (int j = 0; j < 4; ++j) bs[j] = b_s[g * 128 + 16 * w + 4 * fq + j];
    LDS_BARRIER();
#pragma unroll
    for (int ni = 0; ni < 24; ++ni) { const int cl = 16 * ni + fr; const float gn = v_gain[384 * g + cl];
#pragma unroll
        for (int j = 0; j < 4; ++j) sM[(16 * w + 4 * fq + j) * 392 + cl] = (bfu)f2bf(acc[0][ni][j] * gn + bs[j]); }
    LDS_BARRIER();
    {
#pragma unroll
      for (int k = 0; k < 12; ++k) { const int i = tid + 512 * k, t = i / 48, c8 = i - t * 48; const u32x4 mv = *(const LAS u32x4*)(sM + t * 392 + 8 * c8); u32x4 o;
#pragma unroll
          for (int j = 0; j < 4; ++j) o[j] = pk2(bf2f(uv[k][j] & 0xffffu) * bf2f(mv[j] & 0xffffu), bf2f(uv[k][j] >> 16) * bf2f(mv[j] >> 16));
          *(u32x4*)(Uo + (size_t)(128 * n + t) * 3072 + 384 * g + 8 * c8) = o; } }
    LDS_BARRIER();
}
template <int PASS> DI void lr_unit(LAS unsigned char* lds, int unit, const bfu* __restrict__ P, const bfu* __restrict__ WAX, const float* __restrict__ conv_w, const float* __restrict__ conv_b,
                                    const float* __restrict__ b_a, const float* __restrict__ b_x, const float* __restrict__ lam, float* AGG, bfu* __restrict__ A2, bfu* __restrict__ XBUF, bfu* __restrict__ BBUF, int tid) {
    asm volatile("" : "+v"(tid));
    const int tile = unit / 12, n = unit - tile * 12, ch0 = 128 * n, w = tid >> 6, lane = tid & 63, fr = lane & 15, fq = lane >> 4;
    LAS bfu* sB = (LAS bfu*)lds; LAS bfu* sA = (LAS bfu*)(lds + 69632); LAS float* sa = (LAS float*)(lds + 87040); LAS float* sb = (LAS float*)(lds + 120064);
    LAS float* sAgg = (LAS float*)(lds + 153088); LAS float* sAgg2 = (LAS float*)(lds + 157184);
    const int ch = tid & 127, seg = tid >> 7;
    stage_rows<8>(sB, 136, WAX + (size_t)n * 32768, 128, 16, tid);
    const float cw0 = conv_w[ch0 + ch], cw1 = conv_w[1536 + ch0 + ch], cw2 = conv_w[3072 + ch0 + ch], cw3 = conv_w[4608 + ch0 + ch], cb = conv_b[ch0 + ch];
    float spv[4], bav[4], bxv[4];
#pragma unroll
    for (int ni = 0; ni < 4; ++ni) { const int c2 = 64 * (w >> 2) + 16 * ni + fr; spv[ni] = -8.0f * LOG2E * log1pf(__expf(-lam[ch0 + c2])); bav[ni] = b_a[ch0 + c2]; bxv[ni] = b_x[ch0 + c2]; }
    float carryP = 1.f, carryH = 0.f;
    if (PASS == 2) { const int lo = (tile * seg) >> 2, hi = (tile * (seg + 1)) >> 2; float Pq = 1.f, Hq = 0.f;
        for (int k = lo; k < hi; ++k) { const float2 ag = *(const float2*)(AGG + ((size_t)k * 1536 + ch0 + ch) * 2); Hq = ag.x * Hq + ag.y; Pq *= ag.x; }
        sAgg2[(seg * 128 + ch) * 2] = Pq; sAgg2[(seg * 128 + ch) * 2 + 1] = Hq;
        __syncthreads();
#pragma unroll
        for (int s = 0; s < 4; ++s) carryH = sAgg2[(s * 128 + ch) * 2] * carryH + sAgg2[(s * 128 + ch) * 2 + 1]; }
    bfu xr[19], gr[16];
#define LR_LOADS(sb) do { const int tb_ = 256 * tile + 64 * (sb) + 16 * seg; \
        _Pragma("unroll") for (int k = 0; k < 19; ++k) { const int tt = tb_ - 3 + k; xr[k] = (tt >= 0) ? P[(size_t)tt * 3072 + 1536 + ch0 + ch] : (bfu)0; } \
        if (PASS == 2) { _Pragma("unroll") for (int k = 0; k < 16; ++k) gr[k] = P[(size_t)(tb_ + k) * 3072 + ch0 + ch]; } } while (0)
    LR_LOADS(0);
    for (int sub = 0; sub < 4; ++sub) {
        const int t0 = 256 * tile + 64 * sub, tb = t0 + 16 * seg;
        { float xv[19];
#pragma unroll
          for (int k = 0; k < 19; ++k) xv[k] = bf2f(xr[k]);
#pragma unroll
          for (int k = 0; k < 16; ++k) { const float xc = cb + cw0 * xv[k] + cw1 * xv[k + 1] + cw2 * xv[k + 2] + cw3 * xv[k + 3]; sA[(16 * seg + k) * 136 + ch] = (bfu)f2bf(xc); } }
        float gt[16];
        if (PASS == 2) {
#pragma unroll
            for (int k = 0; k < 16; ++k) gt[k] = bf2f(gr[k]); }
        if (sub < 3) LR_LOADS(sub + 1);
        LDS_BARRIER();
        { const int wrow = w & 3, half = w >> 2;
          f32x4 ar[1][4], ai[1][4];
#pragma unroll
          for (int ni = 0; ni < 4; ++ni) { ar[0][ni] = (f32x4){0.f, 0.f, 0.f, 0.f}; ai[0][ni] = (f32x4){0.f, 0.f, 0.f, 0.f}; }
          wave_mma<1, 4>(ar, sA + (16 * wrow) * 136, 136, sB + (64 * half) * 136, 136, 128, fr, fq);
          wave_mma<1, 4>(ai, sA + (16 * wrow) * 136, 136, sB + (128 + 64 * half) * 136, 136, 128, fr, fq);
#pragma unroll
          for (int ni = 0; ni < 4; ++ni) { const int c2 = 64 * half + 16 * ni + fr;
#pragma unroll
              for (int j = 0; j < 4; ++j) { const int t = 16 * wrow + 4 * fq + j; const float r = sigmoidf_(ar[0][ni][j] + bav[ni]), ig = sigmoidf_(ai[0][ni][j] + bxv[ni]);
                  const float xl = r * spv[ni], a = __builtin_amdgcn_exp2f(xl), bb = __builtin_amdgcn_sqrtf(fmaxf(1.0f - a * a, 1e-12f)) * (ig * bf2f(sA[t * 136 + c2]));
                  sa[t * 129 + c2] = xl; sb[t * 129 + c2] = bb; } } }
        LDS_BARRIER();
        { float Pp = 1.f, H = 0.f;
#pragma unroll
          for (int k = 0; k < 16; ++k) { const float xl = sa[(16 * seg + k) * 129 + ch], bbv = sb[(16 * seg + k) * 129 + ch], a = __builtin_amdgcn_exp2f(xl); H = a * H + bbv; Pp *= a;
              if (PASS == 1) { XBUF[(size_t)(tb + k) * 1536 + ch0 + ch] = (bfu)f2bf(xl); BBUF[(size_t)(tb + k) * 1536 + ch0 + ch] = (bfu)f2bf(bbv); } }
          sAgg[(seg * 128 + ch) * 2] = Pp; sAgg[(seg * 128 + ch) * 2 + 1] = H; }
        LDS_BARRIER();
        if (PASS == 1) {
#pragma unroll
            for (int s = 0; s < 4; ++s) { const float p = sAgg[(s * 128 + ch) * 2], hh = sAgg[(s * 128 + ch) * 2 + 1]; carryH = p * carryH + hh; carryP *= p; }
        } else {
            float h = carryH;
            for (int s = 0; s < seg; ++s) h = sAgg[(s * 128 + ch) * 2] * h + sAgg[(s * 128 + ch) * 2 + 1];
#pragma unroll
            for (int k = 0; k < 16; ++k) { h = __builtin_amdgcn_exp2f(sa[(16 * seg + k) * 129 + ch]) * h + sb[(16 * seg + k) * 129 + ch]; A2[(size_t)(tb + k) * 1536 + ch0 + ch] = (bfu)f2bf(h * gelu_tanh(gt[k])); }
#pragma unroll
            for (int s = 0; s < 4; ++s) carryH = sAgg[(s * 128 + ch) * 2] * carryH + sAgg[(s * 128 + ch) * 2 + 1];
        }
        LDS_BARRIER();
    }
#undef LR_LOADS
    if (PASS == 1 && seg == 0) *(float2*)(AGG + ((size_t)tile * 1536 + ch0 + ch) * 2) = make_float2(carryP, carryH);
}
DI void lr_stream_unit(LAS unsigned char* lds, int unit, const bfu* __restrict__ P, const bfu* __restrict__ XBUF, const bfu* __restrict__ BBUF, const float* __restrict__ AGG, bfu* __restrict__ A2, int tid) {
    asm volatile("" : "+v"(tid));
    const int tile = unit / 12, n = unit - tile * 12, ch0 = 128 * n, ch = tid & 127, seg = tid >> 7, tb = 256 * tile + 64 * seg;
    LAS float* sAgg = (LAS float*)lds; LAS float* sAgg2 = (LAS float*)(lds + 4096);
    const unsigned base = (unsigned)tb * 1536u + (unsigned)(ch0 + ch), gbase = (unsigned)tb * 3072u + (unsigned)(ch0 + ch);
    float Pp = 1.f, H = 0.f;
    for (int hb = 0; hb < 4; ++hb) { bfu xr[16], br[16];
#pragma unroll
        for (int k = 0; k < 16; ++k) { xr[k] = XBUF[base + (unsigned)(16 * hb + k) * 1536u]; br[k] = BBUF[base + (unsigned)(16 * hb + k) * 1536u]; }
#pragma unroll
        for (int k = 0; k < 16; ++k) { const float a = __builtin_amdgcn_exp2f(bf2f(xr[k])); H = a * H + bf2f(br[k]); Pp *= a; } }
    sAgg[(seg * 128 + ch) * 2] = Pp; sAgg[(seg * 128 + ch) * 2 + 1] = H;
    { const int lo = (tile * seg) >> 2, hi = (tile * (seg + 1)) >> 2; float Pq = 1.f, Hq = 0.f;
      int k = lo;
      for (; k + 4 <= hi; k += 4) { float2 ag[4];
#pragma unroll
          for (int q = 0; q < 4; ++q) ag[q] = *(const float2*)(AGG + ((size_t)(k + q) * 1536 + ch0 + ch) * 2);
#pragma unroll
          for (int q = 0; q < 4; ++q) { Hq = ag[q].x * Hq + ag[q].y; Pq *= ag[q].x; } }
      for (; k < hi; ++k) { const float2 ag = *(const float2*)(AGG + ((size_t)k * 1536 + ch0 + ch) * 2); Hq = ag.x * Hq + ag.y; Pq *= ag.x; }
      sAgg2[(seg * 128 + ch) * 2] = Pq; sAgg2[(seg * 128 + ch) * 2 + 1] = Hq; }
    LDS_BARRIER();
    float h = 0.f;
#pragma unroll
    for (int s = 0; s < 4; ++s) h = sAgg2[(s * 128 + ch) * 2] * h + sAgg2[(s * 128 + ch) * 2 + 1];
    for (int s = 0; s < seg; ++s) h = sAgg[(s * 128 + ch) * 2] * h + sAgg[(s * 128 + ch) * 2 + 1];
    for (int hb = 0; hb < 4; ++hb) { bfu xr[16], br[16], gr[16];
#pragma unroll
        for (int k = 0; k < 16; ++k) { xr[k] = XBUF[base + (unsigned)(16 * hb + k) * 1536u]; br[k] = BBUF[base + (unsigned)(16 * hb + k) * 1536u]; gr[k] = P[gbase + (unsigned)(16 * hb + k) * 3072u]; }
#pragma unroll
        for (int k = 0; k < 16; ++k) { h = __builtin_amdgcn_exp2f(bf2f(xr[k])) * h + bf2f(br[k]); A2[base + (unsigned)(16 * hb + k) * 1536u] = (bfu)f2bf(h * gelu_tanh(bf2f(gr[k]))); } }
    LDS_BARRIER();
}
DI void da_combine(bfu* O0, const bfu* O1, const float* lamp, int gwave, int nwaves, int lane) {
    asm volatile("" : "+v"(lane));
    const float s01 = wave_sum(lamp[lane] * lamp[64 + lane]), s23 = wave_sum(lamp[128 + lane] * lamp[192 + lane]);
    const float lmb = __expf(s01) - __expf(s23) + 0.2f;
    for (int grp0 = gwave * 4 + (lane >> 4); grp0 < T * 8; grp0 += nwaves * 8) {
        size_t base[2]; u32x4 a[2], bq[2]; bool ok[2];
#pragma unroll
        for (int q = 0; q < 2; ++q) { const int grp = grp0 + q * nwaves * 4; ok[q] = grp < T * 8; const int gg = ok[q] ? grp : grp0; base[q] = (size_t)(gg >> 3) * 1024 + (gg & 7) * 128 + (lane & 15) * 8; a[q] = *(const u32x4*)(O0 + base[q]); bq[q] = *(const u32x4*)(O1 + base[q]); }
#pragma unroll
        for (int q = 0; q < 2; ++q) { float o[8], ss = 0.f;
#pragma unroll
            for (int j = 0; j < 4; ++j) { o[2 * j] = bf2f(a[q][j] & 0xffffu) - lmb * bf2f(bq[q][j] & 0xffffu); o[2 * j + 1] = bf2f(a[q][j] >> 16) - lmb * bf2f(bq[q][j] >> 16); ss += o[2 * j] * o[2 * j] + o[2 * j + 1] * o[2 * j + 1]; }
            ss += __shfl_xor(ss, 1); ss += __shfl_xor(ss, 2); ss += __shfl_xor(ss, 4); ss += __shfl_xor(ss, 8);
            const float rstd = __builtin_amdgcn_rsqf(ss * (1.0f / 128.0f) + EPS); u32x4 r;
#pragma unroll
            for (int j = 0; j < 4; ++j) r[j] = pk2(o[2 * j] * rstd, o[2 * j + 1] * rstd);
            if (ok[q]) *(u32x4*)(O0 + base[q]) = r; } }
}
struct Args { const float* in[31]; float* out; unsigned char* ws; };
#define GAS __attribute__((address_space(1)))
DI unsigned char* opq(unsigned char* p) { GAS unsigned char* g = (GAS unsigned char*)p; asm volatile("" : "+s"(g)); return (unsigned char*)g; }
#define TID_O() ({ int t_ = threadIdx.x; asm volatile("" : "+v"(t_)); t_; })
DI const float* inp(const Args& a, int i) { asm volatile("" : "+s"(i)); const GAS float* g = (const GAS float*)a.in[i]; asm volatile("" : "+s"(g)); return (const float*)g; }
#define STAT ((float*)(opq(ws) + WS_STAT))
#define SGSTAT ((float*)(opq(ws) + WS_SGSTAT))
#define RTSS ((float*)(opq(ws) + WS_RTSS))
#define LRAGG ((float*)(opq(ws) + WS_LRAGG))
#define XB ((bfu*)(opq(ws) + WS_XB))
#define W1IN ((bfu*)(opq(ws) + WS_W1IN))
#define W1OUT ((bfu*)(opq(ws) + WS_W1OUT))
#define W2IN ((bfu*)(opq(ws) + WS_W2IN))
#define W2OUT ((bfu*)(opq(ws) + WS_W2OUT))
#define WMIN ((bfu*)(opq(ws) + WS_WMIN))
#define WMOUT ((bfu*)(opq(ws) + WS_WMOUT))
#define WAX ((bfu*)(opq(ws) + WS_WAX))
#define ACT ((bfu*)(opq(ws) + WS_ACT))
#define SR ((bfu*)(opq(ws) + WS_SR))
DI void convert_weights(const Args& args, unsigned char* ws, int groups, int l, int widx, int nw, LAS float* scr, int lane_o) {
    constexpr int I_FIN = (D / 64) * (2 * FF / 32), I_FOUT = (FF / 64) * (D / 32);
    const float* wmi; const float* wmo; int NMI, KMO, MAPI = 0, gmask = 0x7fffffff; const float* gmo = nullptr; float gsc = 1.0f;
    if (l == 0) { wmi = inp(args, 8); wmo = inp(args, 13); NMI = 3072; KMO = 1024; MAPI = 2; gmo = inp(args, 12); gmask = 127; gsc = 0.8f; }
    else if (l == 1) { wmi = inp(args, 14); wmo = inp(args, 16); NMI = 6144; KMO = 2048; gmo = inp(args, 15); }
    else if (l == 2) { wmi = inp(args, 17); wmo = inp(args, 21); NMI = 6144; KMO = 3072; }
    else { wmi = inp(args, 22); wmo = inp(args, 30); NMI = 3072; KMO = 1536; }
    const int nAi = (groups & 1) ? I_FIN : 0, nAo = (groups & 1) ? I_FOUT : 0, nCi = (groups & 4) ? I_FIN : 0, nCo = (groups & 4) ? I_FOUT : 0;
    const int I_MI = (groups & 2) ? (D / 64) * (NMI / 32) : 0, I_MO = (groups & 2) ? (KMO / 64) * (D / 32) : 0, I_AX = ((groups & 2) && l == 3) ? 192 : 0;
    const int NIT = nAi + nAo + nCi + nCo + I_MI + I_MO + I_AX;
    for (int it = widx; it < NIT; it += nw) { CvItem cur; f32x4 cv[8]; float cg[8]; int r = it;
        do {
            if (r < nAi) { cv_make(cur, r, inp(args, 2) + (size_t)l * D * 2 * FF, D, 2 * FF, W1IN, 1, inp(args, 1) + l * D, 0x7fffffff, 1.0f); break; } r -= nAi;
            if (r < nCi) { cv_make(cur, r, inp(args, 6) + (size_t)l * D * 2 * FF, D, 2 * FF, W2IN, 1, inp(args, 5) + l * D, 0x7fffffff, 1.0f); break; } r -= nCi;
            if (r < nAo) { cv_make(cur, r, inp(args, 3) + (size_t)l * FF * D, FF, D, W1OUT, 0, nullptr, 0, 1.0f); break; } r -= nAo;
            if (r < nCo) { cv_make(cur, r, inp(args, 7) + (size_t)l * FF * D, FF, D, W2OUT, 0, nullptr, 0, 1.0f); break; } r -= nCo;
            if (r < I_MI) { cv_make(cur, r, wmi, D, NMI, WMIN, MAPI, inp(args, 4) + l * D, 0x7fffffff, 1.0f); break; } r -= I_MI;
            if (r < I_MO) { cv_make(cur, r, wmo, KMO, D, WMOUT, 0, gmo, gmask, gsc); break; } r -= I_MO;
            { const int nwx = r >> 3, itx = r & 7, n = nwx >> 1, which = nwx & 1;
              cv_make(cur, itx, (which ? inp(args, 27) : inp(args, 25)) + (size_t)n * 16384, 128, 128, WAX + (size_t)n * 32768 + which * 16384, 0, nullptr, 0, 1.0f); }
        } while (0);
        cv_load(cur, cv, cg, lane_o); cv_store(cur, cv, cg, scr, lane_o); }
}
#define XB_TMO      128
#define XB_XCNT(j)  (256  + 64 * (j))
#define XB_XSUB(j)  (1280 + 64 * (j))
#define XB_XGEN(j)  (2304 + 64 * (j))
#define XB_TOP      3328
#define XB_TOPGEN   3392
#define XCD_BAR_WORDS 3456
#define XB_SPIN_CAP (1u << 18)

__device__ __forceinline__ unsigned xb_ld(unsigned* p)              { return __hip_atomic_load(p, __ATOMIC_RELAXED, __HIP_MEMORY_SCOPE_AGENT); }
__device__ __forceinline__ unsigned xb_add(unsigned* p, unsigned v) { return __hip_atomic_fetch_add(p, v, __ATOMIC_RELAXED, __HIP_MEMORY_SCOPE_AGENT); }
__device__ __forceinline__ unsigned xb_xcc_id() { return (unsigned)__builtin_amdgcn_s_getreg((3 << 11) | 20) & 0xFu; }
#define XB_SPIN(cond, bar) do { unsigned _sp = 0; while (cond) { __builtin_amdgcn_s_sleep(1); \
    if ((++_sp & 255u) == 0u) { if (xb_ld(&(bar)[XB_TMO])) break; if (_sp > XB_SPIN_CAP) { atomicAdd(&(bar)[XB_TMO], 1u); break; } } } } while (0)

struct XcdBarrier {
    unsigned* bar; unsigned x;
    volatile LAS unsigned* st;
};

__device__ __forceinline__ XcdBarrier xcd_barrier_post(unsigned* bar, volatile LAS unsigned* st) {
    XcdBarrier b; b.bar = bar; b.x = xb_xcc_id(); b.st = st;
    if (threadIdx.x == 0) (void)xb_add(&bar[XB_XCNT(b.x)], 1u);
    return b;
}
__device__ __forceinline__ void xcd_barrier_complete(unsigned* bar, unsigned x, unsigned& nloc, unsigned& nx) {
    const unsigned G = gridDim.x * gridDim.y * gridDim.z;
    unsigned sum, cnt, mine, sp = 0u;
    for (;;) {
        sum = 0u; cnt = 0u; mine = 0u;
#pragma unroll
        for (unsigned j = 0; j < 16; ++j) { const unsigned c = xb_ld(&bar[XB_XCNT(j)]); sum += c; cnt += (c > 0u) ? 1u : 0u; mine = (j == x) ? c : mine; }
        if (sum == G) break;
        __builtin_amdgcn_s_sleep(1);
        if ((++sp & 255u) == 0u) { if (xb_ld(&bar[XB_TMO])) break; if (sp > XB_SPIN_CAP) { atomicAdd(&bar[XB_TMO], 1u); break; } }
    }
    nloc = mine > 0u ? mine : 1u; nx = cnt > 0u ? cnt : 1u;
}

__device__ __forceinline__ void xcd_barrier(const XcdBarrier& b) {
    asm volatile("s_waitcnt vmcnt(0)" ::: "memory");
    __syncthreads();
    if (threadIdx.x == 0) {
        unsigned* bar = b.bar;
        __builtin_amdgcn_s_waitcnt(0);
        unsigned nloc = b.st[0], nx = b.st[1];
        if (nloc == 0u) { xcd_barrier_complete(bar, b.x, nloc, nx); b.st[0] = nloc; b.st[1] = nx; }
        const unsigned old = xb_add(&bar[XB_XSUB(b.x)], 1u);
        const unsigned gen = old / nloc;
        if (old + 1u == (gen + 1u) * nloc) {
            __builtin_amdgcn_fence(__ATOMIC_RELEASE, "agent");
            asm volatile("s_waitcnt vmcnt(0)" ::: "memory");
            const unsigned og = xb_add(&bar[XB_TOP], 1u);
            const unsigned tg = og / nx;
            if (og + 1u == (tg + 1u) * nx) xb_add(&bar[XB_TOPGEN], 1u);
            else XB_SPIN(xb_ld(&bar[XB_TOPGEN]) == tg, bar);
            __builtin_amdgcn_fence(__ATOMIC_ACQUIRE, "agent");
            xb_add(&bar[XB_XGEN(b.x)], 1u);
            asm volatile("s_waitcnt vmcnt(0)" ::: "memory");
        } else {
            XB_SPIN(xb_ld(&bar[XB_XGEN(b.x)]) == gen, bar);
            __builtin_amdgcn_fence(__ATOMIC_ACQUIRE, "agent");
            asm volatile("s_waitcnt vmcnt(0)" ::: "memory");
        }
    }
    __syncthreads();
}

#ifndef REP_ATT
#define REP_ATT 1
#endif
#ifndef REP_FFO
#define REP_FFO 1
#endif
#ifndef REP_RTC
#define REP_RTC 1
#endif
#ifndef REP_SG
#define REP_SG 1
#endif
#ifndef GEMM_ALIGN
#define GEMM_ALIGN true
#endif
#ifndef GEMM_SP2
#define GEMM_SP2 true
#endif
#ifndef REP_CV
#define REP_CV 1
#endif
#ifndef REP_LR
#define REP_LR 1
#endif
#ifndef REP_RTS
#define REP_RTS 1
#endif
#ifndef REP_FFI
#define REP_FFI 1
#endif
__global__ void __launch_bounds__(512, 2) mk_fwd(Args args) {
    extern __shared__ __attribute__((aligned(16))) unsigned char lds_raw[];
    cg::grid_group grid = cg::this_grid();
    LAS unsigned char* lds = (LAS unsigned char*)lds_raw;
    const int G = gridDim.x, bx = blockIdx.x;
    volatile LAS unsigned* bst = (volatile LAS unsigned*)(lds + 163824);
    if (threadIdx.x < 2) bst[threadIdx.x] = 0u;
    if (bx == 0) for (int i = threadIdx.x; i < XCD_BAR_WORDS; i += 512) ((unsigned*)(args.ws + WS_CTL + 4096))[i] = 0u;
    __syncthreads();
    XcdBarrier xbar; xbar.bar = (unsigned*)(args.ws + WS_CTL + 4096); xbar.x = 0; xbar.st = bst;
#define GSYNC() xcd_barrier(xbar)
#define tid TID_O()
#define lane (TID_O() & 63)
#define wave __builtin_amdgcn_readfirstlane(TID_O() >> 6)
#define gwave (bx * 8 + wave)
#define nwaves (G * 8)
#define gtid (bx * 512 + TID_O())
#define gthreads (G * 512)
    unsigned char* ws = args.ws;
    float* OUT = args.out;

#pragma unroll 1
    for (int st = 0; st < 12; ++st) {
        const int l = st / 3, ph = st - 3 * l;
        if (st == 0) {
            const int lane_o = lane; const int gw_o = gwave;
            convert_weights(args, ws, 1, 0, gw_o, nwaves, (LAS float*)(lds + wave * 16384), lane_o);
            if (bx == 0 && TID_O() < 2) ((unsigned*)(opq(ws) + WS_CTL))[64 * TID_O()] = 0u;
                for (int m = gw_o; m < T; m += 2 * nwaves) {
                    const int m2 = m + nwaves; const bool two = m2 < T;
                    const f32x4* xr = (const f32x4*)(inp(args, 0) + (size_t)m * D) + lane_o; const f32x4* xr2 = (const f32x4*)(inp(args, 0) + (size_t)(two ? m2 : m) * D) + lane_o;
                    f32x4 v[4], v2[4];
#pragma unroll
                    for (int j = 0; j < 4; ++j) { v[j] = xr[64 * j]; v2[j] = xr2[64 * j]; }
                    float s = 0.f, s2 = 0.f;
                    unsigned long long* o8 = (unsigned long long*)(XB + (size_t)m * D) + lane_o; unsigned long long* o82 = (unsigned long long*)(XB + (size_t)(two ? m2 : m) * D) + lane_o;
#pragma unroll
                    for (int j = 0; j < 4; ++j) { s += (v[j][0] * v[j][0] + v[j][1] * v[j][1]) + (v[j][2] * v[j][2] + v[j][3] * v[j][3]); s2 += (v2[j][0] * v2[j][0] + v2[j][1] * v2[j][1]) + (v2[j][2] * v2[j][2] + v2[j][3] * v2[j][3]);
                        o8[64 * j] = (unsigned long long)pk2(v[j][0], v[j][1]) | ((unsigned long long)pk2(v[j][2], v[j][3]) << 32);
                        if (two) o82[64 * j] = (unsigned long long)pk2(v2[j][0], v2[j][1]) | ((unsigned long long)pk2(v2[j][2], v2[j][3]) << 32); }
                    s = wave_sum(s); s2 = wave_sum(s2);
                    if (lane_o < 16) { STAT[(size_t)m * 16 + lane_o] = (lane_o == 0) ? s : 0.f; if (two) STAT[(size_t)m2 * 16 + lane_o] = (lane_o == 0) ? s2 : 0.f; } }
            grid.sync(); xbar = xcd_barrier_post((unsigned*)(args.ws + WS_CTL + 4096), bst);
        }
        if (ph != 1) {
            bfu* H = ACT;
            for (int rep = 0; rep < REP_FFI; ++rep)
            { pg8::Gemm g{XB, ph == 0 ? W1IN : W2IN, T, 2 * FF, D}; pg8::StaticOrder S; S.init(T, 2 * FF, G, bx);
              pg8::rstd_table(lds, STAT, S, TID_O());
              pg8::EpiSwiGLU E{H, (const LAS float*)(lds + pg8::RSTD_OFF)};
              pg8::gemm_phase<pg8::EpiSwiGLU, pg8::StaticOrder, GEMM_ALIGN, GEMM_SP2>(lds, g, S, E);
              if (ph == 0 || l < 3) { const int nwg = (T / 256) * (2 * FF / 256), rounds = (nwg + G - 1) / G, nlast = nwg - (rounds - 1) * G;
                  const int grp = (ph == 0) ? (l == 0 ? 6 : 4) : 3, lay = (ph == 0) ? l : l + 1;
                  if (nlast == G) convert_weights(args, ws, grp, lay, gwave, nwaves, (LAS float*)(lds + wave * 16384), lane);
                  else if (bx >= nlast) convert_weights(args, ws, grp, lay, (bx - nlast) * 8 + wave, (G - nlast) * 8, (LAS float*)(lds + wave * 16384), lane); } }
            GSYNC();
            { pg8::Gemm g{H, ph == 0 ? W1OUT : W2OUT, T, D, FF}; pg8::StaticOrder S; S.init(T, D, G, bx);
              pg8::EpiRes E{OUT, XB, STAT, 0.5f, st == 11 ? 1 : 0};
              pg8::gemm_phase<pg8::EpiRes, pg8::StaticOrder, GEMM_ALIGN, GEMM_SP2>(lds, g, S, E); }
            GSYNC();
        } else {
            const bfu* A2 = ACT; int KMO = 1024;
#ifndef DIS_MIX
            if (l == 0) {
                bfu* Qb = ACT; bfu* Kb = ACT + (size_t)T * 1024; bfu* Vb = ACT + (size_t)2 * T * 1024; bfu* O0 = ACT + (size_t)3 * T * 1024; bfu* O1 = ACT + (size_t)4 * T * 1024;
                { pg8::Gemm g{XB, WMIN, T, 3072, D}; pg8::StaticOrder S; S.init(T, 3072, G, bx);
                  pg8::rstd_table(lds, STAT, S, TID_O());
                  pg8::EpiRoute<0> E{Qb, Kb, Vb, nullptr, (const LAS float*)(lds + pg8::RSTD_OFF), nullptr, inp(args, 9), inp(args, 10)};
                  pg8::gemm_phase<pg8::EpiRoute<0>, pg8::StaticOrder, GEMM_ALIGN, GEMM_SP2>(lds, g, S, E); }
                GSYNC();
#ifndef DIS_ATTN
                {
                    const int ln = lane; float gq = fabsf(inp(args, 9)[ln]), gk = fabsf(inp(args, 10)[ln]);
#pragma unroll
                    for (int o = 1; o < 64; o <<= 1) { gq = fmaxf(gq, __shfl_xor(gq, o)); gk = fmaxf(gk, __shfl_xor(gk, o)); }
                    const float bound = 16.0f * gq * gk + 30.0f;
                    volatile LAS unsigned* sU = (volatile LAS unsigned*)(lds + 140 * 1024);
                    for (int rep = 0; rep < REP_ATT; ++rep) {
                    unsigned* qctr = (unsigned*)(opq(ws) + WS_CTL) + 64 * rep;
                    for (;;) {
                        if (TID_O() == 0) sU[0] = atomicAdd(qctr, 1u);
                        __syncthreads();
                        const int u = (int)sU[0];
                        __syncthreads();
                        if (u >= 2048) break;
                        const int hh = 7 - (u >> 8), r = u & 255, qb = 63 - (r >> 2), mm = (r >> 1) & 1, vh = r & 1, hm = hh * 2 + mm;
                        const float slope = exp2f(-(float)(hh + 1)); const float sl2 = slope * LOG2E;
                        const int ks = qb * 256 - (int)ceilf(bound / slope); const int t0 = ks <= 0 ? 0 : ((ks >> 6) & ~1);
                        attn_body::attn_unit<8>(qb, t0, sl2, (const attn_body::bf16*)(Qb + hm * 64), (const attn_body::bf16*)(Kb + hm * 64), (const attn_body::bf16*)(Vb + hh * 128 + vh * 64),
                                                (attn_body::bf16*)((mm ? O1 : O0) + hh * 128 + vh * 64), (char*)lds_raw);
                    }
                    }
                }
#endif
                GSYNC();
                da_combine(O0, O1, inp(args, 11), gwave, nwaves, lane);
                A2 = O0; KMO = 1024;
            } else if (l == 1) {
                bfu* Qb = ACT; bfu* Kb = ACT + (size_t)T * 1024; bfu* Vb = ACT + (size_t)2 * T * 1024; bfu* Gb = ACT + (size_t)4 * T * 1024;
                { pg8::Gemm g{XB, WMIN, T, 6144, D}; pg8::StaticOrder S; S.init(T, 6144, G, bx);
                  pg8::rstd_table(lds, STAT, S, TID_O());
                  pg8::EpiRoute<1> E{Qb, Kb, Vb, Gb, (const LAS float*)(lds + pg8::RSTD_OFF), nullptr, nullptr, nullptr};
                  pg8::gemm_phase<pg8::EpiRoute<1>, pg8::StaticOrder, GEMM_ALIGN, GEMM_SP2>(lds, g, S, E); }
                GSYNC();
#ifndef DIS_RT
                rt_state_phase(lds, bx, G, Kb, Vb, SR, tid);
                GSYNC();
                rt_scan(SR, gtid, gthreads);
                GSYNC();
                for (int u = bx; u < 512; u += G) rt_chunk_unit(lds, u, Qb, Kb, Vb, Vb, Gb, SR, tid);
#endif
                A2 = Vb; KMO = 2048;
            } else if (l == 2) {
                bfu* Ub = ACT; bfu* Vb = ACT + (size_t)T * 3072;
                { pg8::Gemm g{XB, WMIN, T, 6144, D}; pg8::StaticOrder S; S.init(T, 6144, G, bx);
                  pg8::rstd_table(lds, STAT, S, TID_O());
                  pg8::EpiRoute<2> E{Ub, Vb, nullptr, nullptr, (const LAS float*)(lds + pg8::RSTD_OFF), SGSTAT, nullptr, nullptr};
                  pg8::gemm_phase<pg8::EpiRoute<2>, pg8::StaticOrder, GEMM_ALIGN, GEMM_SP2>(lds, g, S, E); }
                GSYNC();
#ifndef DIS_SG
#if REP_SG > 1
                for (int u = bx; u < 1024; u += G) sg_unit(lds, u, Ub, SR, Vb, SGSTAT, inp(args, 19), inp(args, 20), inp(args, 18), tid);
#endif
                for (int u = bx; u < 1024; u += G) sg_unit(lds, u, Ub, Ub, Vb, SGSTAT, inp(args, 19), inp(args, 20), inp(args, 18), tid);
#endif
                A2 = Ub; KMO = 3072;
            } else {
                bfu* P = ACT; bfu* A2w = ACT + (size_t)T * 3072;
                { pg8::Gemm g{XB, WMIN, T, 3072, D}; pg8::StaticOrder S; S.init(T, 3072, G, bx);
                  pg8::rstd_table(lds, STAT, S, TID_O());
                  pg8::EpiRoute<3> E{P, nullptr, nullptr, nullptr, (const LAS float*)(lds + pg8::RSTD_OFF), nullptr, nullptr, nullptr};
                  pg8::gemm_phase<pg8::EpiRoute<3>, pg8::StaticOrder, GEMM_ALIGN, GEMM_SP2>(lds, g, S, E); }
                GSYNC();
#ifndef DIS_LR
                for (int u = bx; u < 768; u += G) lr_unit<1>(lds, u, P, WAX, inp(args, 23), inp(args, 24), inp(args, 26), inp(args, 28), inp(args, 29), LRAGG, A2w, SR, SR + (size_t)T * 1536, tid);
                GSYNC();
                for (int u = bx; u < 768; u += G) lr_stream_unit(lds, u, P, SR, SR + (size_t)T * 1536, LRAGG, A2w, tid);
#endif
                A2 = A2w; KMO = 1536;
            }
#endif
            GSYNC();
            { pg8::Gemm g{A2, WMOUT, T, D, KMO}; pg8::StaticOrder S; S.init(T, D, G, bx);
              pg8::EpiRes E{OUT, XB, STAT, 1.0f, 0};
              pg8::gemm_phase<pg8::EpiRes, pg8::StaticOrder, GEMM_ALIGN, GEMM_SP2>(lds, g, S, E); }
            GSYNC();
        }
    }
}

#undef tid
#undef lane
#undef wave
#undef gwave
#undef nwaves
#undef gtid
#undef gthreads
extern "C" void kernel_launch(void* const* d_in, const int* in_sizes, int n_in, void* d_out, int out_size, void* d_ws, size_t ws_size, hipStream_t stream) {
    static int grid = 0;
    if (grid == 0) {
        if (n_in != 31 || out_size != T * D || ws_size < WS_END) { fprintf(stderr, "kernel_launch: unexpected shapes (n_in %d out %d ws %zu need %zu)\n", n_in, out_size, ws_size, (size_t)WS_END); grid = -1; return; }
        int dev = 0, cus = 0, per_cu = 0;
        (void)hipGetDevice(&dev);
        (void)hipDeviceGetAttribute(&cus, hipDeviceAttributeMultiprocessorCount, dev);
        (void)hipFuncSetAttribute((const void*)mk_fwd, hipFuncAttributeMaxDynamicSharedMemorySize, LDS_BYTES);
        (void)hipOccupancyMaxActiveBlocksPerMultiprocessor(&per_cu, (const void*)mk_fwd, 512, LDS_BYTES);
        (void)hipGetLastError();
        grid = cus;
        fprintf(stderr, "kernel_launch: grid %d (occupancy query %d per CU), ws %zu\n", grid, per_cu, ws_size);
    }
    if (grid < 0) return;
    Args a{};
    for (int i = 0; i < 31; ++i) a.in[i] = (const float*)d_in[i];
    a.out = (float*)d_out; a.ws = (unsigned char*)d_ws;
    void* kargs[] = {&a};
    hipError_t e = hipLaunchCooperativeKernel((void*)mk_fwd, dim3(grid), dim3(512), kargs, LDS_BYTES, stream);
    if (e != hipSuccess) fprintf(stderr, "kernel_launch: cooperative launch failed: %s (grid %d)\n", hipGetErrorString(e), grid);
}
```

Measured before the change: 4.121 ms.

## Process full 128-wide V per attention unit to halve QK^T recomputation

Each attention work unit now handles both 64-column halves of the value head (128 dims) instead of splitting them across two units. The QK^T scores and softmax are therefore computed once per head pair rather than twice, and the unit count drops from 2048 to 1024. To make room, the V LDS slots are doubled, Q fragments are staged through LDS and reloaded each step to save registers, the negm bias vector becomes a scalar offset, and DMA addressing uses scalar-base loads. It also adjusts the weight-conversion grouping and the bound reduction. The cost is more LDS and accumulator registers per unit, plus fewer units, which may hurt occupancy and load balance.

New measurement: 3.946 ms. -4.2%, faster.

```diff
diff --git a/kernel.hip b/kernel.hip
--- a/kernel.hip
+++ b/kernel.hip
@@ -305,10 +305,12 @@
 }
 
 constexpr int NSLOT=3, SLOTB=8192;
-constexpr int LDS_K=0, LDS_V=NSLOT*SLOTB, LDS_WS=2*NSLOT*SLOTB, LDS_OST=LDS_WS+NW*64*4, LDS_BYTES=LDS_OST+NW*4096;
+constexpr int LDS_K=0, LDS_V=NSLOT*SLOTB, LDS_WS=NSLOT*SLOTB+NSLOT*2*SLOTB, LDS_QF=LDS_WS+NW*64*4, LDS_OST=0, LDS_BYTES=LDS_QF+NW*4096;
 constexpr float C2=0.125f*1.4426950408889634f;
 __device__ __forceinline__ void glds16(const void*gsrc,unsigned lds_dst){unsigned keep;
   asm volatile("s_mov_b32 %0, m0\n\ts_mov_b32 m0, %2\n\ts_nop 0\n\tglobal_load_lds_dwordx4 %1, off\n\ts_mov_b32 m0, %0":"=&s"(keep):"v"(gsrc),"s"(lds_dst):"memory");}
+__device__ __forceinline__ void glds16s(const void*sbase,unsigned voff,unsigned lds_dst){unsigned keep;
+  asm volatile("s_mov_b32 %0, m0\n\ts_mov_b32 m0, %3\n\ts_nop 0\n\tglobal_load_lds_dwordx4 %1, %2\n\ts_mov_b32 m0, %0":"=&s"(keep):"v"(voff),"s"(sbase),"s"(lds_dst):"memory");}
 __device__ __forceinline__ float max3f(float a,float b,float c){float r;asm("v_max3_f32 %0, %1, %2, %3":"=v"(r):"v"(a),"v"(b),"v"(c));return r;}
 __device__ __forceinline__ float max2f(float a,float b){float r;asm("v_max_f32_e32 %0, %1, %2":"=v"(r):"v"(a),"v"(b));return r;}
 __device__ __forceinline__ float fadd_s(float a,float b){float r;asm("v_add_f32_e32 %0, %1, %2":"=v"(r):"v"(a),"v"(b));return r;}
@@ -346,11 +348,11 @@
 }
 __device__ __forceinline__ void pv(f32x16*o,int vb,bf16x8 pa0,bf16x8 pa1,bf16x8 pa2,bf16x8 pa3){
   #pragma unroll
-  for(int d0=0;d0<2;++d0){s16x4 lo[4],hi[4];
+  for(int d0=0;d0<4;++d0){s16x4 lo[4],hi[4];
     #pragma unroll
     for(int ks=0;ks<4;++ks){
-      asm volatile("ds_read_b64_tr_b16 %0,%1 offset:%c2":"=&v"(lo[ks]):"v"(vb),"i"(d0*4096+ks*1024):"memory");
-      asm volatile("ds_read_b64_tr_b16 %0,%1 offset:%c2":"=&v"(hi[ks]):"v"(vb),"i"(d0*4096+ks*1024+512):"memory");}
+      asm volatile("ds_read_b64_tr_b16 %0,%1 offset:%c2":"=&v"(lo[ks]):"v"(vb),"i"((d0&1)*4096+(d0>>1)*8192+ks*1024):"memory");
+      asm volatile("ds_read_b64_tr_b16 %0,%1 offset:%c2":"=&v"(hi[ks]):"v"(vb),"i"((d0&1)*4096+(d0>>1)*8192+ks*1024+512):"memory");}
     asm volatile("s_waitcnt lgkmcnt(0)":::"memory");SBAR();
     #define PK(k) (bf16x8){lo[k][0],lo[k][1],lo[k][2],lo[k][3],hi[k][0],hi[k][1],hi[k][2],hi[k][3]}
     o[d0]=__builtin_amdgcn_mfma_f32_32x32x16_bf16(pa0,PK(0),o[d0],0,0,0);
@@ -371,12 +373,12 @@
   const bf16*Kh=Kh0+(long)t0*KVBLK*DM,*Vh=Vh0+(long)t0*KVBLK*DM;
   const unsigned lds0=(unsigned)(uintptr_t)shm;
   float*wsf=(float*)(shm+LDS_WS)+wid*64;
-  const bf16*ksrc=Kh+(long)lane*DM+wid*8;
-  const bf16*vsrc=Vh+(long)(16*(wid&3)+(lane>>2))*DM+(wid>>2)*32+(lane&3)*8;
+  const unsigned kvo=(unsigned)(lane*DM+wid*8)*2u;
+  const unsigned vvo=(unsigned)((16*(wid&3)+(lane>>2))*DM+(wid>>2)*32+(lane&3)*8)*2u;
   const unsigned kdst=lds0+LDS_K+wid*1024, vdst=lds0+LDS_V+wid*1024;
-  #define DMA_K(t,slot) glds16(ksrc+(long)(t)*KVBLK*DM,(unsigned)__builtin_amdgcn_readfirstlane(kdst+(slot)))
-  #define DMA_V(t,slot) glds16(vsrc+(long)(t)*KVBLK*DM,(unsigned)__builtin_amdgcn_readfirstlane(vdst+(slot)))
-  const int vb0=(int)(lds0+LDS_V)+((lane>>4)&1)*32+(lane&3)*8+(4*hi+((lane&15)>>2))*64;
+  #define DMA_K(t,slot) glds16s(Kh+(long)(t)*KVBLK*DM,kvo,(unsigned)__builtin_amdgcn_readfirstlane(kdst+(slot)))
+  #define DMA_V(t,slot) do{ glds16s(Vh+(long)(t)*KVBLK*DM,vvo,(unsigned)__builtin_amdgcn_readfirstlane(vdst+2*(slot))); glds16s(Vh+64+(long)(t)*KVBLK*DM,vvo,(unsigned)__builtin_amdgcn_readfirstlane(vdst+2*(slot)+8192)); }while(0)
+  #define VB0 ((int)(lds0+LDS_V)+((lane>>4)&1)*32+(lane&3)*8+(4*hi+((lane&15)>>2))*64)
   const char*Kbase=shm+LDS_K; bf16x8 kf[8];
   const lds_cptr shm3=(lds_cptr)shm; const lds_cptr kp0=shm3+LDS_K+hi*1024+r32*16; const lds_cptr vp0=shm3+LDS_V+((lane>>4)&1)*32+(lane&3)*8+(4*hi+((lane&15)>>2))*64;
   const int NT=(q0+QB)/KVBLK-t0;
@@ -384,7 +386,11 @@
   bf16x8 qr[4];
   #pragma unroll
   for(int d0=0;d0<4;++d0)qr[d0]=*reinterpret_cast<const bf16x8*>(&Qw[(long)r32*DM+d0*16+hi*8]);
-  float mhat=0.f,l_reg=0.f;f32x16 o[2];o[0]=f32x16{};o[1]=f32x16{};f32x16 negm=f32x16{};asm volatile("":"+v"(negm));
+  lds_cptr qfp=(lds_cptr)shm+LDS_QF+wid*4096+lane*16;
+  #pragma unroll
+  for(int d0=0;d0<4;++d0)*(__attribute__((address_space(3))) bf16x8*)(qfp+d0*1024)=qr[d0];
+  asm volatile("":"+v"(qfp));
+  float mhat=0.f,l_reg=0.f;f32x16 o[4];o[0]=f32x16{};o[1]=f32x16{};o[2]=f32x16{};o[3]=f32x16{};f32x16 negm=f32x16{};asm volatile("":"+v"(negm)); float nb=0.f;
   const int qrel=wid*QBLK+r32;
   const float sl32=32.f*sl2, sl64=64.f*sl2; const float bt0=sl2*(float)(64*t0+4*hi-(q0+qrel));
   #define CMASK(P0,P1,t) do{int jb_=(t)-(NT-4); if(jb_>=0)cmask(P0,P1,jb_,qrel,hi);}while(0)
@@ -392,15 +398,15 @@
   #define START(P0,P1) do{ const float rm=rowmax(P0,P1); resc=false; \
     { const float dl=rm; mhat=fadd_s(mhat,dl); \
       _Pragma("unroll") for(int r=0;r<16;++r){P0[r]=fsub_s(P0[r],dl);P1[r]=fsub_s(P1[r],dl);} \
-      _Pragma("unroll") for(int r=0;r<16;++r)negm[r]=(bt0+sl64-mhat)+sl2*(float)((r&3)+8*(r>>2)); asm volatile("":"+v"(negm)); } \
+      nb=bt0+sl64-mhat; } \
     _Pragma("unroll") for(int r=0;r<16;++r)P0[r]=__builtin_amdgcn_exp2f(P0[r]); }while(0)
   #define RESC() do{ if(resc){ asm volatile("s_waitcnt lgkmcnt(0)":::"memory"); \
-      _Pragma("unroll") for(int d_=0;d_<2;++d_) _Pragma("unroll") for(int r=0;r<16;++r)o[d_][r]*=wsf[crow(r,hi)]; } }while(0)
+      _Pragma("unroll") for(int d_=0;d_<4;++d_) _Pragma("unroll") for(int r=0;r<16;++r)o[d_][r]*=wsf[crow(r,hi)]; } }while(0)
   f32x16 pA0,pA1,pB0,pB1;
   int sl_prev=0,sl_cur=0,sl_next=SLOTB;
   #define ROT() do{sl_prev=sl_cur;sl_cur=sl_next;sl_next=(sl_next==(NSLOT-1)*SLOTB)?0:sl_next+SLOTB;}while(0)
   DMA_K(2,2*SLOTB);
-  WAIT_BAR(3);
+  WAIT_BAR(4);
   qkt(pA0,pA1,Kbase,qr,negm,r32,hi);asm volatile("s_nop 15\n\ts_nop 7":"+v"(pA0),"+v"(pA1));
   _Pragma("unroll") for(int r=0;r<16;++r){const float bb=bt0+sl2*(float)((r&3)+8*(r>>2)); pA0[r]+=bb; pA1[r]+=bb+sl32;}
   CMASK(pA0,pA1,0);
@@ -410,7 +416,7 @@
   DMA_K(3,0);DMA_V(1,SLOTB);
   ROT();
   kload8(kf,kp0+sl_cur);
-  WAIT_BAR(2);
+  WAIT_BAR(3);
   s16x4 vlo[8],vhi[8]; u32x4 pw0,pw1,pw2,pw3;
   #define PKW(P,B) cvtpk_s(P[B],P[B+1])
   #define PAF(k) __builtin_bit_cast(bf16x8,pw##k)
@@ -421,21 +427,24 @@
   #define EX(v) __builtin_amdgcn_exp2f(v)
   #define GAPB(MF,X,B) do{ MF; X[B]=EX(X[B]); X[B+1]=EX(X[B+1]); X[B+2]=EX(X[B+2]); X[B+3]=EX(X[B+3]); PIN(X); SBAR(); }while(0)
   #define VRD(i) do{ vlo[i]=vtr(vp_+(((i)>>2)*4096+((i)&3)*1024)); vhi[i]=vtr(vp_+(((i)>>2)*4096+((i)&3)*1024+512)); }while(0)
+  #define VRD2(i) do{ vlo[i]=vtr(vp_+(8192+((i)>>2)*4096+((i)&3)*1024)); vhi[i]=vtr(vp_+(8192+((i)>>2)*4096+((i)&3)*1024+512)); }while(0)
   #define KRD(G,j) do{ if(G){ kload2(kf,kp0+sl_next,j); SBAR(); } }while(0)
   #define STEP(C0,C1,P0,P1,t,GK,GV,GL) do{ SBAR(); \
-    const lds_cptr vp_=vp0+sl_prev; \
-    VRD(0); SBAR(); float sacc=(P0[0]+P0[1]); \
-    GAPA(C0=__builtin_amdgcn_mfma_f32_32x32x16_bf16(kf[0],qr[0],negm,0,0,0), P0[2],P0[3],P0[4],P0[5],     pw0[0]=PKW(P0,0), pw0[1]=PKW(P0,2), pw0); \
-    VRD(4); SBAR(); GAPA(C1=__builtin_amdgcn_mfma_f32_32x32x16_bf16(kf[1],qr[0],negm,0,0,0), P0[6],P0[7],P0[8],P0[9],     pw0[2]=PKW(P0,4), pw0[3]=PKW(P0,6), pw0); \
-    VRD(1); SBAR(); GAPA(C0=__builtin_amdgcn_mfma_f32_32x32x16_bf16(kf[2],qr[1],C0,0,0,0),   P0[10],P0[11],P0[12],P0[13], pw1[0]=PKW(P0,8), pw1[1]=PKW(P0,10), pw1); \
-    VRD(5); SBAR(); GAPA(C1=__builtin_amdgcn_mfma_f32_32x32x16_bf16(kf[3],qr[1],C1,0,0,0),   P0[14],P0[15],P1[0],P1[1],   pw1[2]=PKW(P0,12),pw1[3]=PKW(P0,14), pw1); \
-    VRD(2); SBAR(); GAPA(C0=__builtin_amdgcn_mfma_f32_32x32x16_bf16(kf[4],qr[2],C0,0,0,0),   P1[2],P1[3],P1[4],P1[5],     pw2[0]=PKW(P1,0), pw2[1]=PKW(P1,2), pw2); \
-    VRD(6); SBAR(); GAPA(C1=__builtin_amdgcn_mfma_f32_32x32x16_bf16(kf[5],qr[2],C1,0,0,0),   P1[6],P1[7],P1[8],P1[9],     pw2[2]=PKW(P1,4), pw2[3]=PKW(P1,6), pw2); \
-    VRD(3); SBAR(); GAPA(C0=__builtin_amdgcn_mfma_f32_32x32x16_bf16(kf[6],qr[3],C0,0,0,0),   P1[10],P1[11],P1[12],P1[13], pw3[0]=PKW(P1,8), pw3[1]=PKW(P1,10), pw3); \
-    VRD(7); SBAR(); GAPA(C1=__builtin_amdgcn_mfma_f32_32x32x16_bf16(kf[7],qr[3],C1,0,0,0),   P1[14],P1[15],0.f,0.f,       pw3[2]=PKW(P1,12),pw3[3]=PKW(P1,14), pw3); \
+    const lds_cptr vp_=vp0+2*sl_prev; \
+    float sacc=(P0[0]+P0[1]); \
+    f32x16 tn_; _Pragma("unroll") for(int r=0;r<16;++r)tn_[r]=nb+sl2*(float)((r&3)+8*(r>>2)); \
+    bf16x8 ql_[4]; _Pragma("unroll") for(int d_=0;d_<4;++d_)ql_[d_]=*(const __attribute__((address_space(3))) bf16x8*)(qfp+d_*1024); \
+    GAPA(C0=__builtin_amdgcn_mfma_f32_32x32x16_bf16(kf[0],ql_[0],tn_,0,0,0), P0[2],P0[3],P0[4],P0[5],     pw0[0]=PKW(P0,0), pw0[1]=PKW(P0,2), pw0); \
+    GAPA(C1=__builtin_amdgcn_mfma_f32_32x32x16_bf16(kf[1],ql_[0],tn_,0,0,0), P0[6],P0[7],P0[8],P0[9],     pw0[2]=PKW(P0,4), pw0[3]=PKW(P0,6), pw0); \
+    GAPA(C0=__builtin_amdgcn_mfma_f32_32x32x16_bf16(kf[2],ql_[1],C0,0,0,0),   P0[10],P0[11],P0[12],P0[13], pw1[0]=PKW(P0,8), pw1[1]=PKW(P0,10), pw1); \
+    GAPA(C1=__builtin_amdgcn_mfma_f32_32x32x16_bf16(kf[3],ql_[1],C1,0,0,0),   P0[14],P0[15],P1[0],P1[1],   pw1[2]=PKW(P0,12),pw1[3]=PKW(P0,14), pw1); \
+    GAPA(C0=__builtin_amdgcn_mfma_f32_32x32x16_bf16(kf[4],ql_[2],C0,0,0,0),   P1[2],P1[3],P1[4],P1[5],     pw2[0]=PKW(P1,0), pw2[1]=PKW(P1,2), pw2); \
+    GAPA(C1=__builtin_amdgcn_mfma_f32_32x32x16_bf16(kf[5],ql_[2],C1,0,0,0),   P1[6],P1[7],P1[8],P1[9],     pw2[2]=PKW(P1,4), pw2[3]=PKW(P1,6), pw2); \
+    GAPA(C0=__builtin_amdgcn_mfma_f32_32x32x16_bf16(kf[6],ql_[3],C0,0,0,0),   P1[10],P1[11],P1[12],P1[13], pw3[0]=PKW(P1,8), pw3[1]=PKW(P1,10), pw3); \
+    GAPA(C1=__builtin_amdgcn_mfma_f32_32x32x16_bf16(kf[7],ql_[3],C1,0,0,0),   P1[14],P1[15],0.f,0.f,       pw3[2]=PKW(P1,12),pw3[3]=PKW(P1,14), pw3); \
     l_reg+=sacc; \
     if(GK){DMA_K((t)+3,sl_cur);} if(GV){DMA_V((t)+1,sl_next);} \
-    _Pragma("unroll") for(int r=0;r<16;++r){C1[r]+=sl32; negm[r]+=sl64;} \
+    _Pragma("unroll") for(int r=0;r<16;++r){C1[r]+=sl32;} nb+=sl64; \
     CMASK(C0,C1,t); \
     { float a=MX3(C0[0],C0[1],C1[0]),b=MX3(C0[2],C0[3],C1[1]); a=MX3(a,C1[2],C1[3]); \
       _Pragma("unroll") for(int r=4;r<16;r+=4){a=MX3(a,C0[r],C0[r+1]);b=MX3(b,C0[r+2],C0[r+3]);a=MX3(a,C1[r],C1[r+1]);b=MX3(b,C1[r+2],C1[r+3]);} \
@@ -443,28 +452,36 @@
       resc=false; \
       if(__builtin_expect(__any(rm>(float)THRL),0)){ const float dl=__builtin_fmaxf(rm,0.f); mhat+=dl; \
         _Pragma("unroll") for(int r=0;r<16;++r){C0[r]-=dl;C1[r]-=dl;} \
-        _Pragma("unroll") for(int r=0;r<16;++r)negm[r]-=dl; asm volatile("":"+v"(negm)); \
+        nb-=dl; \
         const float f=__builtin_amdgcn_exp2f(-dl); l_reg*=f; if(hi==0)wsf[r32]=f; resc=true; } } \
     SBAR(); \
+    VRD(0);VRD(4);VRD(1);VRD(5); asm volatile("s_waitcnt lgkmcnt(0)":::"memory"); SBAR(); \
     GAPB(o[0]=__builtin_amdgcn_mfma_f32_32x32x16_bf16(PAF(0),VFR(0),o[0],0,0,0), C0,0); \
     GAPB(o[1]=__builtin_amdgcn_mfma_f32_32x32x16_bf16(PAF(0),VFR(4),o[1],0,0,0), C0,4); \
     KRD(GL,0); GAPB(o[0]=__builtin_amdgcn_mfma_f32_32x32x16_bf16(PAF(1),VFR(1),o[0],0,0,0), C0,8); \
     KRD(GL,1); GAPB(o[1]=__builtin_amdgcn_mfma_f32_32x32x16_bf16(PAF(1),VFR(5),o[1],0,0,0), C0,12); \
+    VRD(2);VRD(6);VRD(3);VRD(7); asm volatile("s_waitcnt lgkmcnt(0)":::"memory"); SBAR(); \
     KRD(GL,2); GAPB(o[0]=__builtin_amdgcn_mfma_f32_32x32x16_bf16(PAF(2),VFR(2),o[0],0,0,0), C1,0); \
     KRD(GL,3); GAPB(o[1]=__builtin_amdgcn_mfma_f32_32x32x16_bf16(PAF(2),VFR(6),o[1],0,0,0), C1,4); \
     GAPB(o[0]=__builtin_amdgcn_mfma_f32_32x32x16_bf16(PAF(3),VFR(3),o[0],0,0,0), C1,8); \
     GAPB(o[1]=__builtin_amdgcn_mfma_f32_32x32x16_bf16(PAF(3),VFR(7),o[1],0,0,0), C1,12); \
+    VRD2(0);VRD2(4);VRD2(1);VRD2(5); asm volatile("s_waitcnt lgkmcnt(0)":::"memory"); SBAR(); \
+    o[2]=__builtin_amdgcn_mfma_f32_32x32x16_bf16(PAF(0),VFR(0),o[2],0,0,0); o[3]=__builtin_amdgcn_mfma_f32_32x32x16_bf16(PAF(0),VFR(4),o[3],0,0,0); \
+    o[2]=__builtin_amdgcn_mfma_f32_32x32x16_bf16(PAF(1),VFR(1),o[2],0,0,0); o[3]=__builtin_amdgcn_mfma_f32_32x32x16_bf16(PAF(1),VFR(5),o[3],0,0,0); SBAR(); \
+    VRD2(2);VRD2(6);VRD2(3);VRD2(7); asm volatile("s_waitcnt lgkmcnt(0)":::"memory"); SBAR(); \
+    o[2]=__builtin_amdgcn_mfma_f32_32x32x16_bf16(PAF(2),VFR(2),o[2],0,0,0); o[3]=__builtin_amdgcn_mfma_f32_32x32x16_bf16(PAF(2),VFR(6),o[3],0,0,0); \
+    o[2]=__builtin_amdgcn_mfma_f32_32x32x16_bf16(PAF(3),VFR(3),o[2],0,0,0); o[3]=__builtin_amdgcn_mfma_f32_32x32x16_bf16(PAF(3),VFR(7),o[3],0,0,0); SBAR(); \
     }while(0)
   int t=1;
   #undef CMASK
   #define CMASK(P0,P1,t) do{}while(0)
   for(;t+5<NT;t+=2){
-    STEP(pB0,pB1,pA0,pA1,t,true,true,true);     WAIT_BAR(2); RESC(); ROT();
-    STEP(pA0,pA1,pB0,pB1,t+1,true,true,true);   WAIT_BAR(2); RESC(); ROT();
+    STEP(pB0,pB1,pA0,pA1,t,true,true,true);     WAIT_BAR(3); RESC(); ROT();
+    STEP(pA0,pA1,pB0,pB1,t+1,true,true,true);   WAIT_BAR(3); RESC(); ROT();
   }
   #undef CMASK
   #define CMASK(P0,P1,t) do{int jb_=(t)-(NT-4); if(jb_>=0)cmask(P0,P1,jb_,qrel,hi);}while(0)
-  #define ENDW(tt) do{ if((tt)+3<NT){WAIT_BAR(2);} else if((tt)+2<NT){WAIT_BAR(1);} else {WAIT_BAR(0);} }while(0)
+  #define ENDW(tt) do{ if((tt)+3<NT){WAIT_BAR(3);} else if((tt)+2<NT){WAIT_BAR(2);} else {WAIT_BAR(0);} }while(0)
   for(;t+1<NT;t+=2){
     STEP(pB0,pB1,pA0,pA1,t,(t+3<NT),(t+1<NT),(t+1<NT));       ENDW(t);   RESC(); ROT();
     STEP(pA0,pA1,pB0,pB1,t+1,(t+4<NT),(t+2<NT),(t+2<NT));     ENDW(t+1); RESC(); ROT();
@@ -472,7 +489,7 @@
   STEP(pB0,pB1,pA0,pA1,NT-1,false,false,false); RESC();
   { float sacc=pB0[0]+pB0[1]; _Pragma("unroll") for(int r=2;r<16;++r)sacc+=pB0[r]; _Pragma("unroll") for(int r=0;r<16;++r)sacc+=pB1[r]; l_reg+=sacc;
     pw0=(u32x4){PKW(pB0,0),PKW(pB0,2),PKW(pB0,4),PKW(pB0,6)};pw1=(u32x4){PKW(pB0,8),PKW(pB0,10),PKW(pB0,12),PKW(pB0,14)};pw2=(u32x4){PKW(pB1,0),PKW(pB1,2),PKW(pB1,4),PKW(pB1,6)};pw3=(u32x4){PKW(pB1,8),PKW(pB1,10),PKW(pB1,12),PKW(pB1,14)};
-    SBAR(); pv(o,vb0+sl_cur,PAF(0),PAF(1),PAF(2),PAF(3)); }
+    SBAR(); pv(o,VB0+2*sl_cur,PAF(0),PAF(1),PAF(2),PAF(3)); }
   #undef PKW
   #undef PAF
   #undef VFR
@@ -482,6 +499,7 @@
   #undef GAPB
   #undef EX
   #undef VRD
+  #undef VRD2
   #undef KRD
   #undef STEP
   #undef ENDW
@@ -491,14 +509,15 @@
   #pragma unroll
   for(int r=0;r<16;++r)rli[r]=__builtin_amdgcn_rcpf(wsf[32+crow(r,hi)]);
   bf16*Ow=Oh+(long)(q0+wid*QBLK)*DM;
-  { bf16*stg=(bf16*)(shm+LDS_OST)+wid*2048;
+  asm volatile("s_waitcnt lgkmcnt(0)\n\ts_barrier":::"memory");
+  { bf16*stg=(bf16*)(shm+LDS_OST)+wid*4096;
     #pragma unroll
     for(int r=0;r<16;++r){const int orow=crow(r,hi);
       #pragma unroll
-      for(int d0=0;d0<2;++d0)stg[orow*64+d0*32+r32]=__float2bfloat16(o[d0][r]*rli[r]);}
+      for(int d0=0;d0<4;++d0)stg[orow*128+d0*32+r32]=__float2bfloat16(o[d0][r]*rli[r]);}
     asm volatile("s_waitcnt lgkmcnt(0)":::"memory");
     #pragma unroll
-    for(int i=0;i<4;++i){const int row=i*8+(lane>>3),ch=lane&7; const u32x4 v=*(const u32x4*)(stg+row*64+ch*8); ATTN_STORE16(Ow+(long)row*DM+ch*8,v);} }
+    for(int i=0;i<8;++i){const int row=i*4+(lane>>4),ch=lane&15; const u32x4 v=*(const u32x4*)(stg+row*128+ch*8); ATTN_STORE16(Ow+(long)row*DM+ch*8,v);} }
   asm volatile("s_waitcnt lgkmcnt(0)\n\ts_barrier":::"memory");
   #undef DMA_K
   #undef DMA_V
@@ -1044,7 +1063,7 @@
         const int l = st / 3, ph = st - 3 * l;
         if (st == 0) {
             const int lane_o = lane; const int gw_o = gwave;
-            convert_weights(args, ws, 1, 0, gw_o, nwaves, (LAS float*)(lds + wave * 16384), lane_o);
+            convert_weights(args, ws, 3, 0, gw_o, nwaves, (LAS float*)(lds + wave * 16384), lane_o);
             if (bx == 0 && TID_O() < 2) ((unsigned*)(opq(ws) + WS_CTL))[64 * TID_O()] = 0u;
                 for (int m = gw_o; m < T; m += 2 * nwaves) {
                     const int m2 = m + nwaves; const bool two = m2 < T;
@@ -1070,7 +1089,7 @@
               pg8::EpiSwiGLU E{H, (const LAS float*)(lds + pg8::RSTD_OFF)};
               pg8::gemm_phase<pg8::EpiSwiGLU, pg8::StaticOrder, GEMM_ALIGN, GEMM_SP2>(lds, g, S, E);
               if (ph == 0 || l < 3) { const int nwg = (T / 256) * (2 * FF / 256), rounds = (nwg + G - 1) / G, nlast = nwg - (rounds - 1) * G;
-                  const int grp = (ph == 0) ? (l == 0 ? 6 : 4) : 3, lay = (ph == 0) ? l : l + 1;
+                  const int grp = (ph == 0) ? 4 : 3, lay = (ph == 0) ? l : l + 1;
                   if (nlast == G) convert_weights(args, ws, grp, lay, gwave, nwaves, (LAS float*)(lds + wave * 16384), lane);
                   else if (bx >= nlast) convert_weights(args, ws, grp, lay, (bx - nlast) * 8 + wave, (G - nlast) * 8, (LAS float*)(lds + wave * 16384), lane); } }
             GSYNC();
@@ -1090,10 +1109,12 @@
                 GSYNC();
 #ifndef DIS_ATTN
                 {
-                    const int ln = lane; float gq = fabsf(inp(args, 9)[ln]), gk = fabsf(inp(args, 10)[ln]);
-#pragma unroll
-                    for (int o = 1; o < 64; o <<= 1) { gq = fmaxf(gq, __shfl_xor(gq, o)); gk = fmaxf(gk, __shfl_xor(gk, o)); }
-                    const float bound = 16.0f * gq * gk + 30.0f;
+                    int ln = lane; asm volatile("" : "+v"(ln));
+                    float gq = fabsf(inp(args, 9)[ln]), gk = fabsf(inp(args, 10)[ln]);
+#pragma unroll
+                    for (int o = 1; o < 64; o <<= 1) { const int src = (ln ^ o) << 2;
+                        gq = fmaxf(gq, __int_as_float(__builtin_amdgcn_ds_bpermute(src, __float_as_int(gq)))); gk = fmaxf(gk, __int_as_float(__builtin_amdgcn_ds_bpermute(src, __float_as_int(gk)))); }
+                    const float bound = __int_as_float(__builtin_amdgcn_readfirstlane(__float_as_int(16.0f * gq * gk + 30.0f)));
                     volatile LAS unsigned* sU = (volatile LAS unsigned*)(lds + 140 * 1024);
                     for (int rep = 0; rep < REP_ATT; ++rep) {
                     unsigned* qctr = (unsigned*)(opq(ws) + WS_CTL) + 64 * rep;
@@ -1102,12 +1123,12 @@
                         __syncthreads();
                         const int u = (int)sU[0];
                         __syncthreads();
-                        if (u >= 2048) break;
-                        const int hh = 7 - (u >> 8), r = u & 255, qb = 63 - (r >> 2), mm = (r >> 1) & 1, vh = r & 1, hm = hh * 2 + mm;
+                        if (u >= 1024) break;
+                        const int hh = 7 - (u >> 7), r = u & 127, qb = 63 - (r >> 1), mm = r & 1, hm = hh * 2 + mm;
                         const float slope = exp2f(-(float)(hh + 1)); const float sl2 = slope * LOG2E;
                         const int ks = qb * 256 - (int)ceilf(bound / slope); const int t0 = ks <= 0 ? 0 : ((ks >> 6) & ~1);
-                        attn_body::attn_unit<8>(qb, t0, sl2, (const attn_body::bf16*)(Qb + hm * 64), (const attn_body::bf16*)(Kb + hm * 64), (const attn_body::bf16*)(Vb + hh * 128 + vh * 64),
-                                                (attn_body::bf16*)((mm ? O1 : O0) + hh * 128 + vh * 64), (char*)lds_raw);
+                        attn_body::attn_unit<8>(qb, t0, sl2, (const attn_body::bf16*)(Qb + hm * 64), (const attn_body::bf16*)(Kb + hm * 64), (const attn_body::bf16*)(Vb + hh * 128),
+                                                (attn_body::bf16*)((mm ? O1 : O0) + hh * 128), (char*)lds_raw);
                     }
                     }
                 }
```
